# Performance work log

Hardware: AMD Instinct MI355X
Metric: run time of the kernel (lower is better)

The kernel has to match this reference:

```python
import math
import jax, jax.numpy as jnp
from jax import lax

D_MODEL = 1024
BATCH = 4
SEQ = 8192
DEPTH = 1

MIX_WIDTH = D_MODEL
SSD_WIDTH = MIX_WIDTH // 2
SSD_HEAD_DIM = 64
SSD_HEADS = SSD_WIDTH // SSD_HEAD_DIM
SSD_GROUPS = 2
SSD_HEADS_PER_GROUP = SSD_HEADS // SSD_GROUPS
D_STATE = 128
CONV_K = 5
CHUNK = 128
ATTN_WIDTH = MIX_WIDTH - SSD_WIDTH
HEAD_DIM = 64
ATTN_HEADS = ATTN_WIDTH // HEAD_DIM
ATTN_KV_HEADS = 2
Q_PER_KV = ATTN_HEADS // ATTN_KV_HEADS
WINDOW = 128
BLOCK = 128
ROPE_DIMS = HEAD_DIM // 4
ROPE_THETA = 500000.0
D_FF = 2816
N_MOD = 9
EPS = 1e-6
DT_MIN = 0.001
DT_MAX = 0.1
A_MIN = 1.0
A_MAX = 16.0

CONV_DIM = SSD_WIDTH + 2 * SSD_GROUPS * D_STATE
N_DT = 2 * SSD_HEADS
KV_WIDTH = ATTN_KV_HEADS * HEAD_DIM
S_Z = SSD_WIDTH
S_XBC = S_Z + CONV_DIM
S_DT = S_XBC + N_DT
S_Q = S_DT + ATTN_WIDTH
S_K = S_Q + KV_WIDTH
IN_WIDTH = S_K + KV_WIDTH


def _rms(t):
    tf = t.astype(jnp.float32)
    return tf * lax.rsqrt(jnp.mean(tf * tf, axis=-1, keepdims=True) + EPS)


def _ada_norm(h, gain, shift, scale):
    return _rms(h) * gain * (1.0 + scale) + shift


def _swiglu(u, wg, wu, wd):
    return (jax.nn.silu(u @ wg) * (u @ wu)) @ wd


def _ssd_chunked(xs, dt, a, bm, cm, strict):
    b_, s_, g, r, p = xs.shape
    n = bm.shape[-1]
    nc = s_ // CHUNK
    da = (dt * a).reshape(b_, nc, CHUNK, g, r)
    xdt = (xs * dt[..., None]).reshape(b_, nc, CHUNK, g, r, p)
    bc = bm.reshape(b_, nc, CHUNK, g, n)
    cc = cm.reshape(b_, nc, CHUNK, g, n)
    cs = jnp.cumsum(jnp.moveaxis(da, (1, 2), (3, 4)), axis=-1)
    seg = cs[..., :, None] - cs[..., None, :]
    mask = jnp.tril(jnp.ones((CHUNK, CHUNK), dtype=bool), k=-1 if strict else 0)
    lmat = jnp.exp(jnp.where(mask, seg, -jnp.inf))
    cb = jnp.einsum('bclgn,bcsgn->bgcls', cc, bc)
    y_diag = jnp.einsum('bgcls,bgrcls,bcsgrp->bclgrp', cb, lmat, xdt)
    decay_states = jnp.exp(cs[..., -1:] - cs)
    states = jnp.einsum('bclgn,bgrcl,bclgrp->bcgrpn', bc, decay_states, xdt)
    chunk_decay = jnp.exp(cs[..., -1])

    def step(hstate, inp):
        st, dec = inp
        return hstate * dec[..., None, None] + st, hstate

    h0 = jnp.zeros((b_, g, r, p, n), jnp.float32)
    _, h_in = lax.scan(step, h0, (jnp.moveaxis(states, 1, 0), jnp.moveaxis(chunk_decay, -1, 0)))
    h_in = jnp.moveaxis(h_in, 0, 1)
    y_off = jnp.einsum('bclgn,bcgrpn,bgrcl->bclgrp', cc, h_in, jnp.exp(cs))
    return (y_diag + y_off).reshape(b_, s_, g, r, p)


def _partial_rope(t, positions):
    half = ROPE_DIMS // 2
    inv = ROPE_THETA ** (-jnp.arange(half, dtype=jnp.float32) * 2.0 / ROPE_DIMS)
    ang = positions.astype(jnp.float32)[:, :, None, None] * inv
    cos, sin = jnp.cos(ang), jnp.sin(ang)
    t1, t2, rest = t[..., :half], t[..., half:ROPE_DIMS], t[..., ROPE_DIMS:]
    return jnp.concatenate([t1 * cos - t2 * sin, t2 * cos + t1 * sin, rest], axis=-1)


def _window_attention(q, k, v, sink_logit):
    b_, s_ = q.shape[:2]
    nb = s_ // BLOCK
    qb = q.reshape(b_, nb, BLOCK, ATTN_KV_HEADS, Q_PER_KV, HEAD_DIM)

    def band(t):
        tp = jnp.pad(t, ((0, 0), (BLOCK, BLOCK), (0, 0), (0, 0)))
        tp = tp.reshape(b_, nb + 2, BLOCK, ATTN_KV_HEADS, HEAD_DIM)
        return jnp.concatenate([tp[:, :-2], tp[:, 1:-1], tp[:, 2:]], axis=2)

    kb, vb = band(k), band(v)
    scores = jnp.einsum('bnqkgd,bnjkd->bnkgqj', qb, kb) * (HEAD_DIM ** -0.5)
    qi = jnp.arange(nb)[:, None] * BLOCK + jnp.arange(BLOCK)[None, :]
    kj = jnp.arange(nb)[:, None] * BLOCK - BLOCK + jnp.arange(3 * BLOCK)[None, :]
    valid = (jnp.abs(qi[:, :, None] - kj[:, None, :]) <= WINDOW) & ((kj >= 0) & (kj < s_))[:, None, :]
    scores = jnp.where(valid[None, :, None, None], scores.astype(jnp.float32), -jnp.inf)
    sink = sink_logit.astype(jnp.float32).reshape(ATTN_KV_HEADS, Q_PER_KV)[:, :, None, None]
    m = jnp.maximum(jnp.max(scores, axis=-1, keepdims=True), sink)
    pr = jnp.exp(scores - m)
    denom = jnp.sum(pr, axis=-1, keepdims=True) + jnp.exp(sink - m)
    out = jnp.einsum('bnkgqj,bnjkd->bnqkgd', pr / denom, vb)
    return out.reshape(b_, s_, ATTN_WIDTH)


def _token_mix(u, positions, w_in, conv_w, conv_b, dt_bias, a_log, d_skip, ssd_norm_w,
               q_norm_w, k_norm_w, sink_logit, w_out):
    b_, s_, _ = u.shape
    proj = u @ w_in
    z, xbc, dt_raw, q, k, v = jnp.split(proj, [S_Z, S_XBC, S_DT, S_Q, S_K], axis=-1)
    pad = CONV_K // 2
    xbc = lax.conv_general_dilated(xbc, conv_w.astype(xbc.dtype)[:, None, :], (1,), [(pad, pad)],
                                   dimension_numbers=('NWC', 'WIO', 'NWC'),
                                   feature_group_count=CONV_DIM) + conv_b
    xbc = jax.nn.silu(xbc)
    xs, bm, cm = jnp.split(xbc, [SSD_WIDTH, SSD_WIDTH + SSD_GROUPS * D_STATE], axis=-1)
    xs = xs.reshape(b_, s_, SSD_GROUPS, SSD_HEADS_PER_GROUP, SSD_HEAD_DIM)
    bm = bm.reshape(b_, s_, SSD_GROUPS, D_STATE)
    cm = cm.reshape(b_, s_, SSD_GROUPS, D_STATE)
    dt = jax.nn.softplus(dt_raw.reshape(b_, s_, 2, SSD_GROUPS, SSD_HEADS_PER_GROUP)
                         + dt_bias.reshape(2, SSD_GROUPS, SSD_HEADS_PER_GROUP))
    a = -jnp.exp(a_log.astype(jnp.float32)).reshape(2, SSD_GROUPS, SSD_HEADS_PER_GROUP)
    y_fwd = _ssd_chunked(xs, dt[:, :, 0], a[0], bm, cm, strict=False)
    flip = lambda t: jnp.flip(t, axis=1)
    y_bwd = flip(_ssd_chunked(flip(xs), flip(dt[:, :, 1]), a[1], flip(bm), flip(cm), strict=True))
    y = y_fwd + y_bwd + xs * d_skip.reshape(SSD_GROUPS, SSD_HEADS_PER_GROUP)[:, :, None]
    y = y.reshape(b_, s_, SSD_WIDTH) * jax.nn.silu(z)
    y_ssd = _rms(y) * ssd_norm_w
    q = q.reshape(b_, s_, ATTN_HEADS, HEAD_DIM)
    k = k.reshape(b_, s_, ATTN_KV_HEADS, HEAD_DIM)
    v = v.reshape(b_, s_, ATTN_KV_HEADS, HEAD_DIM)
    q = _partial_rope(_rms(q) * q_norm_w, positions)
    k = _partial_rope(_rms(k) * k_norm_w, positions)
    q = q.reshape(b_, s_, ATTN_KV_HEADS, Q_PER_KV, HEAD_DIM)
    y_attn = _window_attention(q, k, v, sink_logit)
    return jnp.concatenate([y_ssd, y_attn], axis=-1) @ w_out


def setup_inputs(seed: int = 0) -> dict:
    key = jax.random.key(seed)
    ks = jax.random.split(key, 24)
    f32 = jnp.float32
    L = DEPTH

    def nrm(k, shape, s):
        return jax.random.normal(k, shape, f32) * s

    x = nrm(ks[0], (BATCH, SEQ, D_MODEL), 1.0)
    c = nrm(ks[1], (BATCH, D_MODEL), 1.0)
    positions = jnp.tile(jnp.arange(SEQ, dtype=jnp.int32)[None, :], (BATCH, 1))
    w_ada = nrm(ks[2], (L, D_MODEL, N_MOD * D_MODEL), 0.5 * D_MODEL ** -0.5)
    b_ada = nrm(ks[3], (L, N_MOD * D_MODEL), 0.01)
    norm_ffn1 = 1.0 + nrm(ks[4], (L, D_MODEL), 0.01)
    ffn1_wg = nrm(ks[5], (L, D_MODEL, D_FF), D_MODEL ** -0.5)
    ffn1_wu = nrm(ks[6], (L, D_MODEL, D_FF), D_MODEL ** -0.5)
    ffn1_wd = nrm(ks[7], (L, D_FF, D_MODEL), D_FF ** -0.5)
    norm_mix = 1.0 + nrm(ks[8], (L, D_MODEL), 0.01)
    w_in = nrm(ks[9], (L, D_MODEL, IN_WIDTH), D_MODEL ** -0.5)
    conv_w = nrm(ks[10], (L, CONV_K, CONV_DIM), CONV_K ** -0.5)
    conv_b = nrm(ks[11], (L, CONV_DIM), 0.01)
    dt0 = jnp.exp(jax.random.uniform(ks[12], (L, 2, SSD_HEADS), f32, math.log(DT_MIN), math.log(DT_MAX)))
    dt_bias = dt0 + jnp.log(-jnp.expm1(-dt0))
    a_log = jnp.log(jax.random.uniform(ks[13], (L, 2, SSD_HEADS), f32, A_MIN, A_MAX))
    d_skip = 1.0 + nrm(ks[14], (L, SSD_HEADS), 0.01)
    ssd_norm_w = 1.0 + nrm(ks[15], (L, SSD_WIDTH), 0.01)
    q_norm_w = 1.0 + nrm(ks[16], (L, HEAD_DIM), 0.01)
    k_norm_w = 1.0 + nrm(ks[17], (L, HEAD_DIM), 0.01)
    sink_logit = nrm(ks[18], (L, ATTN_HEADS), 0.5)
    w_out = nrm(ks[19], (L, MIX_WIDTH, D_MODEL), MIX_WIDTH ** -0.5)
    norm_ffn2 = 1.0 + nrm(ks[20], (L, D_MODEL), 0.01)
    ffn2_wg = nrm(ks[21], (L, D_MODEL, D_FF), D_MODEL ** -0.5)
    ffn2_wu = nrm(ks[22], (L, D_MODEL, D_FF), D_MODEL ** -0.5)
    ffn2_wd = nrm(ks[23], (L, D_FF, D_MODEL), D_FF ** -0.5)
    return {"x": x, "c": c, "positions": positions, "w_ada": w_ada, "b_ada": b_ada,
            "norm_ffn1": norm_ffn1, "ffn1_wg": ffn1_wg, "ffn1_wu": ffn1_wu, "ffn1_wd": ffn1_wd,
            "norm_mix": norm_mix, "w_in": w_in, "conv_w": conv_w, "conv_b": conv_b,
            "dt_bias": dt_bias, "a_log": a_log, "d_skip": d_skip, "ssd_norm_w": ssd_norm_w,
            "q_norm_w": q_norm_w, "k_norm_w": k_norm_w, "sink_logit": sink_logit, "w_out": w_out,
            "norm_ffn2": norm_ffn2, "ffn2_wg": ffn2_wg, "ffn2_wu": ffn2_wu, "ffn2_wd": ffn2_wd}


def reference(x, c, positions, w_ada, b_ada, norm_ffn1, ffn1_wg, ffn1_wu, ffn1_wd, norm_mix,
              w_in, conv_w, conv_b, dt_bias, a_log, d_skip, ssd_norm_w, q_norm_w, k_norm_w,
              sink_logit, w_out, norm_ffn2, ffn2_wg, ffn2_wu, ffn2_wd):
    h = x.astype(jnp.float32)
    cs = jax.nn.silu(c.astype(jnp.float32))
    b_ = c.shape[0]
    for l in range(DEPTH):
        mod = (cs @ w_ada[l] + b_ada[l]).reshape(b_, N_MOD, 1, D_MODEL)
        sh1, sc1, g1, sh2, sc2, g2, sh3, sc3, g3 = [mod[:, i] for i in range(N_MOD)]
        h = h + 0.5 * (1.0 + g1) * _swiglu(_ada_norm(h, norm_ffn1[l], sh1, sc1),
                                           ffn1_wg[l], ffn1_wu[l], ffn1_wd[l])
        u = _ada_norm(h, norm_mix[l], sh2, sc2)
        h = h + (1.0 + g2) * _token_mix(u, positions, w_in[l], conv_w[l], conv_b[l], dt_bias[l],
                                        a_log[l], d_skip[l], ssd_norm_w[l], q_norm_w[l],
                                        k_norm_w[l], sink_logit[l], w_out[l])
        h = h + 0.5 * (1.0 + g3) * _swiglu(_ada_norm(h, norm_ffn2[l], sh3, sc3),
                                           ffn2_wg[l], ffn2_wu[l], ffn2_wd[l])
    return h.astype(x.dtype)
```

## Files before the change

### kernel.hip

```cpp
#include <hip/hip_runtime.h>
#include <hip/hip_cooperative_groups.h>
#include <cstdio>
#include <cstdint>
namespace cg = cooperative_groups;
namespace pg8 {
#define PG8_LAS __attribute__((address_space(3)))
typedef unsigned short bf16_t;
typedef short bf16x8 __attribute__((ext_vector_type(8)));
typedef float f32x4 __attribute__((ext_vector_type(4)));
typedef unsigned u32x4 __attribute__((ext_vector_type(4)));
constexpr int BM = 256, BK = 64, HALF = 128, HTB = HALF * BK * 2  , STAGE_BYTES = 8 * HTB, NXCD = 8, WGM = 2;

__host__ __device__ __forceinline__ int lds_byte(int r, int c) { const int st = (r >> 4) * 2 + (c >> 5), rr = r & 15, cc = c & 31, ob = rr * 64 + cc * 2; return st * 1024 + (ob ^ (((ob >> 9) & 1) << 5)); }
__host__ __device__ __forceinline__ void stage_rc(int b, int& R, int& C) { const int st = b / 1024, sb = b % 1024, swz = sb ^ (((sb >> 9) & 1) << 5); R = (st >> 1) * 16 + swz / 64; C = (st & 1) * 32 + (swz % 64) / 2; }
__host__ __device__ __forceinline__ int perm32(int rho) { const int n = rho >> 4, i = rho & 15; return 8 * (i >> 2) + 4 * n + (i & 3); }

struct Unit { int pm, pn; };
struct Gemm { const bf16_t* A; const bf16_t* Bt; int M, N, K; size_t bstep; int pmb; };

struct StaticOrder {
    int nM, nN, nwg, G, c, wgm;
    __host__ __device__ void init(int M, int N, int G_, int c_, int wgm_ = WGM) { nM = M / BM; nN = N / BM; nwg = nM * nN; G = G_; c = c_; wgm = wgm_; }
    __host__ __device__ bool next(int i, Unit& u) const {
        const long L = (long)i * G + c; if (L >= nwg) return false;
        int wgid = (int)L; { const int q = nwg / NXCD, r = nwg % NXCD, xcd = wgid % NXCD, off = wgid / NXCD; wgid = (xcd < r ? xcd * (q + 1) : r * (q + 1) + (xcd - r) * q) + off; }
        const int nig = wgm * nN, gid = wgid / nig, fm = gid * wgm, gsz = (nM - fm) < wgm ? (nM - fm) : wgm;
        u.pm = fm + ((wgid % nig) % gsz); u.pn = (wgid % nig) / gsz; return true;
    }
    __device__ __forceinline__ void a_ready(const Unit&) const {}
    __device__ __forceinline__ void done(const Unit&) const {}
};

__device__ __forceinline__ unsigned cvt_pk_bf16(float lo, float hi) { unsigned r; asm volatile("v_cvt_pk_bf16_f32 %0, %1, %2" : "=v"(r) : "v"(lo), "v"(hi)); return r; }
template <class Epi, class Sched, bool ALIGN_EPI = false, bool SP2 = false>
__device__ __forceinline__ void gemm_phase(PG8_LAS unsigned char* lds, const Gemm g, const Sched& S, const Epi& E) {
    const int tid = threadIdx.x, wid = __builtin_amdgcn_readfirstlane(tid >> 6), lane = tid & 63, wr = wid >> 2, wc = wid & 3, fr = lane & 15, fq = lane >> 4;
    const int K = g.K, nt = K / BK;
    unsigned voffA[2], voffB[2];
#pragma unroll
    for (int i = 0; i < 2; ++i) { int R, C; stage_rc(tid * 16 + i * 8192, R, C); const int Rb = Epi::PERM ? ((R & ~31) + perm32(R & 31)) : R;
        voffA[i] = (unsigned)(R * K + C) * 2u; voffB[i] = (unsigned)(Rb * K + C) * 2u; }
    const size_t kstep = (size_t)(BK * 2);
    const size_t hstep = (size_t)HALF * K * 2;
    const size_t tstep = 2 * hstep;
    const unsigned ldsw = (unsigned)wid * 1024u;
    const int aoff = lds_byte(wr * 64 + fr, fq * 8), boff = lds_byte(wc * 32 + fr, fq * 8);
#define PG8_SA(b, h) (((b) * 2 + (h)) * HTB)
#define PG8_SB(b, h) ((4 + (b) * 2 + (h)) * HTB)
#define PG8_STAGE(bufoff, gbase, voff) do { _Pragma("unroll") for (int _i = 0; _i < 2; ++_i) \
        __builtin_amdgcn_global_load_lds((const unsigned*)((const char*)(gbase) + (voff)[_i]), (PG8_LAS unsigned*)(lds + (bufoff) + ldsw + _i * 8192), 16, 0, 0); } while (0)
#define PG8_LDA(dst, b, h) do { _Pragma("unroll") for (int m = 0; m < 4; ++m) _Pragma("unroll") for (int k = 0; k < 2; ++k) dst[m][k] = *(const PG8_LAS bf16x8*)(lds + PG8_SA(b, h) + aoff + m * 2048 + k * 1024); } while (0)
#define PG8_LDB(dst, b, h) do { _Pragma("unroll") for (int n = 0; n < 2; ++n) _Pragma("unroll") for (int k = 0; k < 2; ++k) dst[n][k] = *(const PG8_LAS bf16x8*)(lds + PG8_SB(b, h) + boff + n * 2048 + k * 1024); } while (0)
#define PG8_MMA(ai, bj, At, Bt) do { __builtin_amdgcn_s_setprio(1); _Pragma("unroll") for (int m = 0; m < 4; ++m) _Pragma("unroll") for (int n = 0; n < 2; ++n) _Pragma("unroll") for (int k = 0; k < 2; ++k) \
        acc[ai][bj][m][n] = __builtin_amdgcn_mfma_f32_16x16x32_bf16(Bt[n][k], At[m][k], acc[ai][bj][m][n], 0, 0, 0); __builtin_amdgcn_s_setprio(0); } while (0)
#define PG8_WAIT_V(n) asm volatile("s_waitcnt vmcnt(" #n ")" ::: "memory")
#define PG8_WAIT_L(n) asm volatile("s_waitcnt lgkmcnt(" #n ")" ::: "memory")
#define PG8_BAR __builtin_amdgcn_s_barrier()
#define PG8_SCHED __builtin_amdgcn_sched_barrier(0)
    Unit cur, nxt; int ui = 0;
    if (!S.next(0, cur)) return;
    f32x4 acc[2][2][4][2];
#pragma unroll
    for (int a = 0; a < 2; ++a)
#pragma unroll
        for (int b = 0; b < 2; ++b)
#pragma unroll
            for (int m = 0; m < 4; ++m)
#pragma unroll
                for (int n = 0; n < 2; ++n) acc[a][b][m][n] = (f32x4){0.f, 0.f, 0.f, 0.f};
    bf16x8 At[4][2], B0[2][2], B1[2][2];
    const char* cA = (const char*)g.A + (size_t)cur.pm * tstep; const char* cB = (const char*)g.Bt + (size_t)cur.pn * tstep + (size_t)(cur.pm / g.pmb) * g.bstep;
    S.a_ready(cur);
    if constexpr (SP2) {
        PG8_STAGE(PG8_SB(0, 0), cB, voffB); PG8_STAGE(PG8_SB(0, 1), cB + hstep, voffB); PG8_STAGE(PG8_SA(0, 0), cA, voffA); PG8_STAGE(PG8_SA(0, 1), cA + hstep, voffA);
        if (wr == 1) PG8_BAR;
        PG8_WAIT_V(2); PG8_BAR;
        PG8_STAGE(PG8_SB(1, 0), cB + kstep, voffB); PG8_STAGE(PG8_SA(1, 0), cA + kstep, voffA); PG8_STAGE(PG8_SB(1, 1), cB + hstep + kstep, voffB);
        PG8_WAIT_V(6); PG8_BAR;
    } else {
        PG8_STAGE(PG8_SB(0, 0), cB, voffB); PG8_STAGE(PG8_SA(0, 0), cA, voffA); PG8_STAGE(PG8_SB(0, 1), cB + hstep, voffB); PG8_STAGE(PG8_SA(0, 1), cA + hstep, voffA);
        if (wr == 1) PG8_BAR;
        PG8_WAIT_V(4); PG8_BAR;
        PG8_STAGE(PG8_SB(1, 0), cB + kstep, voffB); PG8_STAGE(PG8_SA(1, 0), cA + kstep, voffA); PG8_STAGE(PG8_SB(1, 1), cB + hstep + kstep, voffB);
        PG8_WAIT_V(6); PG8_BAR;
    }
    for (;;) {
        const bool has_next = S.next(ui + 1, nxt);
        const char* nA = has_next ? (const char*)g.A + (size_t)nxt.pm * tstep : cA; const char* nB = has_next ? (const char*)g.Bt + (size_t)nxt.pn * tstep + (size_t)(nxt.pm / g.pmb) * g.bstep : cB;
        for (int t = 0; t < nt; t += 2) {
            const bool last = (t == nt - 2);
            const char* a1 = cA + (size_t)(t + 1) * kstep;
            const char* a2 = last ? nA : cA + (size_t)(t + 2) * kstep; const char* b2 = last ? nB : cB + (size_t)(t + 2) * kstep;
            const char* a3 = a2 + kstep; const char* b3 = b2 + kstep;
            if (last && has_next) S.a_ready(nxt);
            if constexpr (SP2) {
            PG8_LDB(B0, 0, 0); PG8_LDB(B1, 0, 1); PG8_SCHED; PG8_LDA(At, 0, 0); PG8_STAGE(PG8_SA(1, 1), a1 + hstep, voffA);
            PG8_WAIT_V(8); PG8_WAIT_L(0); PG8_BAR; PG8_MMA(0, 0, At, B0); PG8_MMA(0, 1, At, B1); PG8_BAR; PG8_SCHED;
            PG8_LDA(At, 0, 1); PG8_STAGE(PG8_SB(0, 0), b2, voffB); PG8_STAGE(PG8_SB(0, 1), b2 + hstep, voffB); PG8_STAGE(PG8_SA(0, 0), a2, voffA);
            PG8_WAIT_V(8); PG8_WAIT_L(0); PG8_BAR; PG8_MMA(1, 0, At, B0); PG8_MMA(1, 1, At, B1); PG8_BAR; PG8_SCHED;
            PG8_LDB(B0, 1, 0); PG8_LDB(B1, 1, 1); PG8_SCHED; PG8_LDA(At, 1, 0); PG8_STAGE(PG8_SA(0, 1), a2 + hstep, voffA);
            PG8_WAIT_V(8); PG8_WAIT_L(0); PG8_BAR; PG8_MMA(0, 0, At, B0); PG8_MMA(0, 1, At, B1); PG8_BAR; PG8_SCHED;
            PG8_LDA(At, 1, 1); PG8_STAGE(PG8_SB(1, 0), b3, voffB); PG8_STAGE(PG8_SB(1, 1), b3 + hstep, voffB); PG8_STAGE(PG8_SA(1, 0), a3, voffA);
            PG8_WAIT_V(8); PG8_WAIT_L(0); PG8_BAR; PG8_MMA(1, 0, At, B0); PG8_MMA(1, 1, At, B1); PG8_BAR; PG8_SCHED;
            } else {
            PG8_LDB(B0, 0, 0); PG8_SCHED; PG8_LDA(At, 0, 0); PG8_STAGE(PG8_SA(1, 1), a1 + hstep, voffA);
            PG8_WAIT_L(8); PG8_BAR; PG8_WAIT_L(0); PG8_MMA(0, 0, At, B0); PG8_BAR; PG8_SCHED;
            PG8_LDB(B1, 0, 1); PG8_STAGE(PG8_SB(0, 0), b2, voffB);
            PG8_BAR; PG8_WAIT_L(0); PG8_MMA(0, 1, At, B1); PG8_BAR;
            PG8_LDA(At, 0, 1); PG8_STAGE(PG8_SA(0, 0), a2, voffA);
            PG8_BAR; PG8_WAIT_L(0); PG8_MMA(1, 0, At, B0); PG8_BAR; PG8_SCHED;
            PG8_STAGE(PG8_SB(0, 1), b2 + hstep, voffB);
            PG8_WAIT_V(6); PG8_BAR; PG8_MMA(1, 1, At, B1); PG8_BAR;
            PG8_LDB(B0, 1, 0); PG8_SCHED; PG8_LDA(At, 1, 0); PG8_STAGE(PG8_SA(0, 1), a2 + hstep, voffA);
            PG8_WAIT_L(8); PG8_BAR; PG8_WAIT_L(0); PG8_MMA(0, 0, At, B0); PG8_BAR; PG8_SCHED;
            PG8_LDB(B1, 1, 1); PG8_STAGE(PG8_SB(1, 0), b3, voffB);
            PG8_BAR; PG8_WAIT_L(0); PG8_MMA(0, 1, At, B1); PG8_BAR;
            PG8_LDA(At, 1, 1); PG8_STAGE(PG8_SA(1, 0), a3, voffA);
            PG8_BAR; PG8_WAIT_L(0); PG8_MMA(1, 0, At, B0); PG8_BAR; PG8_SCHED;
            PG8_STAGE(PG8_SB(1, 1), b3 + hstep, voffB);
            PG8_WAIT_V(6); PG8_BAR; PG8_MMA(1, 1, At, B1); PG8_BAR;
            }
        }
        if constexpr (ALIGN_EPI) { if (wr == 0) PG8_BAR; }
        if constexpr (!Epi::AFTER_DRAIN) { E(acc, cur, wr, wc, fr, fq); S.done(cur); }
        if (!has_next) break;
#pragma unroll
        for (int a = 0; a < 2; ++a)
#pragma unroll
            for (int b = 0; b < 2; ++b)
#pragma unroll
                for (int m = 0; m < 4; ++m)
#pragma unroll
                    for (int n = 0; n < 2; ++n) acc[a][b][m][n] = (f32x4){0.f, 0.f, 0.f, 0.f};
        cur = nxt; cA = nA; cB = nB; ++ui;
        if constexpr (ALIGN_EPI) { if (wr == 1) PG8_BAR; }
    }
    PG8_WAIT_V(0);
    if constexpr (!ALIGN_EPI) { if (wr == 0) PG8_BAR; }
    PG8_BAR;
    if constexpr (Epi::AFTER_DRAIN) { E.fused(acc, cur, wr, wc, fr, fq, lds, wid, lane); S.done(cur); }
#undef PG8_SA
#undef PG8_SB
#undef PG8_STAGE
#undef PG8_LDA
#undef PG8_LDB
#undef PG8_MMA
#undef PG8_WAIT_V
#undef PG8_WAIT_L
#undef PG8_BAR
#undef PG8_SCHED
}
typedef __bf16 bf16x2_t __attribute__((ext_vector_type(2))); typedef float f32x2 __attribute__((ext_vector_type(2)));
__device__ __forceinline__ unsigned pk2(float lo, float hi) { f32x2 v = {lo, hi}; bf16x2_t b = __builtin_convertvector(v, bf16x2_t); return __builtin_bit_cast(unsigned, b); }
__device__ __forceinline__ float silu_f(float v) { return v * __builtin_amdgcn_rcpf(1.0f + __expf(-v)); }
template <bool FUSED> struct EpiSwiGLU {
    static constexpr bool PERM = true, AFTER_DRAIN = false;
    bf16_t* O; const float* rssq; const float* sW; int ldc; int sw_bstride; int rows_per_batch;
    __device__ __forceinline__ void operator()(const f32x4 (&acc)[2][2][4][2], const Unit& u, int wr, int wc, int fr, int fq) const {
        const int row0 = u.pm * BM + wr * 64 + fr, col0 = u.pn * HALF + wc * 32 + 8 * fq;
        f32x4 sg[2], su[2];
        if (FUSED) { const float* sp = sW + (size_t)((u.pm * BM) / rows_per_batch) * sw_bstride + u.pn * BM + wc * 32 + 8 * fq;
            sg[0] = *(const f32x4*)sp; sg[1] = *(const f32x4*)(sp + 4); su[0] = *(const f32x4*)(sp + HALF); su[1] = *(const f32x4*)(sp + HALF + 4); }
#pragma unroll
        for (int ai = 0; ai < 2; ++ai)
#pragma unroll
            for (int m = 0; m < 4; ++m) { bf16_t* rowp = O + (size_t)(row0 + ai * HALF + m * 16) * ldc + col0;
                f32x4 g0 = acc[ai][0][m][0], g1 = acc[ai][0][m][1], u0 = acc[ai][1][m][0], u1 = acc[ai][1][m][1];
                if (FUSED) { const float rs = rsqrtf(rssq[row0 + ai * HALF + m * 16] * (1.f / 1024.f) + 1e-6f); g0 = g0 * rs + sg[0]; g1 = g1 * rs + sg[1]; u0 = u0 * rs + su[0]; u1 = u1 * rs + su[1]; }
                u32x4 w; w.x = pk2(silu_f(g0[0]) * u0[0], silu_f(g0[1]) * u0[1]); w.y = pk2(silu_f(g0[2]) * u0[2], silu_f(g0[3]) * u0[3]);
                w.z = pk2(silu_f(g1[0]) * u1[0], silu_f(g1[1]) * u1[1]); w.w = pk2(silu_f(g1[2]) * u1[2], silu_f(g1[3]) * u1[3]);
                *(u32x4*)rowp = w; }
    }
};
template <bool BASE_BF16, bool OUT_BF16, bool RS = false, bool SSQ = false> struct EpiResid {
    static constexpr bool PERM = true, AFTER_DRAIN = false;
    const void* base; void* out; const float* gate; const float* rssq; float* ossq; int ldc; int gate_bstride; int rows_per_batch; float coef; float rs_inv_n;
    __device__ __forceinline__ void operator()(const f32x4 (&acc)[2][2][4][2], const Unit& u, int wr, int wc, int fr, int fq) const {
        const int row0 = u.pm * BM + wr * 64 + fr, col0 = u.pn * BM + wc * 32 + 8 * fq;
        const float* gp = gate + (size_t)((u.pm * BM) / rows_per_batch) * gate_bstride + col0;
        f32x4 gv[2][2];
#pragma unroll
        for (int bj = 0; bj < 2; ++bj)
#pragma unroll
            for (int n = 0; n < 2; ++n) gv[bj][n] = (*(const f32x4*)(gp + bj * HALF + n * 4) + 1.0f) * coef;
        constexpr int GB = BASE_BF16 ? 4 : 2;
#pragma unroll
        for (int gb = 0; gb < 8; gb += GB) {
            u32x4 braw[GB][2][BASE_BF16 ? 1 : 2];
#pragma unroll
            for (int q = 0; q < GB; ++q) { const int ai = (gb + q) >> 2, m = (gb + q) & 3; const size_t off = (size_t)(row0 + ai * HALF + m * 16) * ldc + col0;
#pragma unroll
                for (int bj = 0; bj < 2; ++bj) {
                    if (BASE_BF16) braw[q][bj][0] = *(const u32x4*)((const bf16_t*)base + off + bj * HALF);
                    else { braw[q][bj][0] = *(const u32x4*)((const float*)base + off + bj * HALF); braw[q][bj][BASE_BF16 ? 0 : 1] = *(const u32x4*)((const float*)base + off + bj * HALF + 4); } } }
#pragma unroll
            for (int q = 0; q < GB; ++q) { const int ai = (gb + q) >> 2, m = (gb + q) & 3; const size_t off = (size_t)(row0 + ai * HALF + m * 16) * ldc + col0;
                float rsc = 1.0f; if (RS) rsc = rsqrtf(rssq[row0 + ai * HALF + m * 16] * rs_inv_n + 1e-6f);
                float sq = 0.f;
#pragma unroll
                for (int bj = 0; bj < 2; ++bj) {
                    f32x4 b0, b1;
                    if (BASE_BF16) { const u32x4 w = braw[q][bj][0];
                        b0 = (f32x4){__uint_as_float(w.x << 16), __uint_as_float(w.x & 0xffff0000u), __uint_as_float(w.y << 16), __uint_as_float(w.y & 0xffff0000u)};
                        b1 = (f32x4){__uint_as_float(w.z << 16), __uint_as_float(w.z & 0xffff0000u), __uint_as_float(w.w << 16), __uint_as_float(w.w & 0xffff0000u)}; }
                    else { b0 = __builtin_bit_cast(f32x4, braw[q][bj][0]); b1 = __builtin_bit_cast(f32x4, braw[q][bj][BASE_BF16 ? 0 : 1]); }
                    f32x4 a0 = acc[ai][bj][m][0], a1 = acc[ai][bj][m][1]; if (RS) { a0 = a0 * rsc; a1 = a1 * rsc; }
                    const f32x4 o0 = b0 + a0 * gv[bj][0], o1 = b1 + a1 * gv[bj][1];
                    if (SSQ) sq += (o0[0] * o0[0] + o0[1] * o0[1]) + (o0[2] * o0[2] + o0[3] * o0[3]) + (o1[0] * o1[0] + o1[1] * o1[1]) + (o1[2] * o1[2] + o1[3] * o1[3]);
                    if (OUT_BF16) { u32x4 w; w.x = pk2(o0[0], o0[1]); w.y = pk2(o0[2], o0[3]); w.z = pk2(o1[0], o1[1]); w.w = pk2(o1[2], o1[3]); *(u32x4*)((bf16_t*)out + off + bj * HALF) = w; }
                    else { *(f32x4*)((float*)out + off + bj * HALF) = o0; *(f32x4*)((float*)out + off + bj * HALF + 4) = o1; }
                }
                if (SSQ) { sq += __shfl_xor(sq, 16); sq += __shfl_xor(sq, 32); if (fq == 0) __hip_atomic_fetch_add(ossq + row0 + ai * HALF + m * 16, sq, __ATOMIC_RELAXED, __HIP_MEMORY_SCOPE_AGENT); }
            }
            asm volatile("" ::: "memory");
        }
    }
};
struct EpiProj {
    static constexpr bool PERM = true, AFTER_DRAIN = false;
    bf16_t* O; float* DT; const float* dt_bias; const float* rssq; const float* sW; int ldc; int nfull; int sw_bstride; int rows_per_batch;
    __device__ __forceinline__ void operator()(const f32x4 (&acc)[2][2][4][2], const Unit& u, int wr, int wc, int fr, int fq) const {
        const int row0 = u.pm * BM + wr * 64 + fr;
        const float* sp = sW + (size_t)((u.pm * BM) / rows_per_batch) * sw_bstride + u.pn * BM + wc * 32 + 8 * fq;
        if (u.pn < nfull) {
            const int col0 = u.pn * BM + wc * 32 + 8 * fq;
            f32x4 sv[2][2];
#pragma unroll
            for (int bj = 0; bj < 2; ++bj) { sv[bj][0] = *(const f32x4*)(sp + bj * HALF); sv[bj][1] = *(const f32x4*)(sp + bj * HALF + 4); }
#pragma unroll
            for (int ai = 0; ai < 2; ++ai)
#pragma unroll
                for (int m = 0; m < 4; ++m) { bf16_t* rowp = O + (size_t)(row0 + ai * HALF + m * 16) * ldc + col0;
                    const float rs = rsqrtf(rssq[row0 + ai * HALF + m * 16] * (1.f / 1024.f) + 1e-6f);
#pragma unroll
                    for (int bj = 0; bj < 2; ++bj) { const f32x4 v0 = acc[ai][bj][m][0] * rs + sv[bj][0], v1 = acc[ai][bj][m][1] * rs + sv[bj][1];
                        u32x4 w; w.x = pk2(v0[0], v0[1]); w.y = pk2(v0[2], v0[3]); w.z = pk2(v1[0], v1[1]); w.w = pk2(v1[2], v1[3]);
                        *(u32x4*)(rowp + bj * HALF) = w; } }
        } else if (wc == 0 && fq < 2) {
            const f32x4 b0 = *(const f32x4*)(dt_bias + 8 * fq) + *(const f32x4*)sp, b1 = *(const f32x4*)(dt_bias + 8 * fq + 4) + *(const f32x4*)(sp + 4);
#pragma unroll
            for (int ai = 0; ai < 2; ++ai)
#pragma unroll
                for (int m = 0; m < 4; ++m) { float* rowp = DT + (size_t)(row0 + ai * HALF + m * 16) * 16 + 8 * fq;
                    const float rs = rsqrtf(rssq[row0 + ai * HALF + m * 16] * (1.f / 1024.f) + 1e-6f);
                    f32x4 v0 = acc[ai][0][m][0] * rs + b0, v1 = acc[ai][0][m][1] * rs + b1;
#pragma unroll
                    for (int j = 0; j < 4; ++j) { v0[j] = v0[j] > 20.f ? v0[j] : log1pf(__expf(v0[j])); v1[j] = v1[j] > 20.f ? v1[j] : log1pf(__expf(v1[j])); }
                    *(f32x4*)rowp = v0; *(f32x4*)(rowp + 4) = v1; }
        }
    }
};
struct EpiNull { static constexpr bool PERM = true, AFTER_DRAIN = false; float* sink;
    __device__ __forceinline__ void operator()(const f32x4 (&acc)[2][2][4][2], const Unit& u, int wr, int wc, int fr, int fq) const {
        f32x4 s = {0.f, 0.f, 0.f, 0.f};
#pragma unroll
        for (int ai = 0; ai < 2; ++ai)
#pragma unroll
            for (int bj = 0; bj < 2; ++bj)
#pragma unroll
                for (int m = 0; m < 4; ++m)
#pragma unroll
                    for (int n = 0; n < 2; ++n) s += acc[ai][bj][m][n];
        if (s[0] + s[1] + s[2] + s[3] == 123.456f) sink[0] = s[0]; }
};
}
#define GAS __attribute__((address_space(1)))
#define LAS __attribute__((address_space(3)))
typedef unsigned short bf16;
typedef unsigned v4u __attribute__((ext_vector_type(4)));
typedef unsigned v2u __attribute__((ext_vector_type(2)));
typedef float f32x4 __attribute__((ext_vector_type(4)));
typedef float f32x16 __attribute__((ext_vector_type(16)));
typedef short bf16x8 __attribute__((ext_vector_type(8)));
typedef short s16x4 __attribute__((ext_vector_type(4)));
typedef short v4i16_t __attribute__((ext_vector_type(4)));
using pg8::pk2; using pg8::silu_f;

constexpr int NWAVES = 8, NTHR = 512;
constexpr int D = 1024, BATCH = 4, SEQ = 8192, M = BATCH * SEQ;
constexpr int DFF = 2816, NGU = 2 * DFF;
constexpr int NPROJ = 2304, NPROJ_PAD = 2560, IN_WIDTH = 2320;
constexpr int PZ = 0, PXBC = 512, PQ = 1536, PK = 2048, PV = 2176;
constexpr int NCHUNK = 64, CH = 128;
constexpr int NMOD = 9 * D;
constexpr float EPS = 1e-6f;
constexpr float LOG2E = 1.4426950408889634f;
constexpr float QSCALE = 0.125f * LOG2E;

constexpr size_t MiB = 1u << 20;
constexpr size_t WS_CTL = 0, CTL_ZERO_BYTES = 1 * MiB;
constexpr size_t CTL_MOD = 65536, CTL_BAR = 16384, CTL_SSQ = 262144, CTL_RSSQ1 = 393216, CTL_RSSQ2 = 524288, CTL_SW2 = 655360, CTL_SW3 = 720896;
constexpr size_t WS_WGU1 = 2 * MiB, WS_WD1 = 13 * MiB, WS_WIN = 19 * MiB, WS_WOUT = 24 * MiB, WS_WGU2 = 26 * MiB, WS_WD2 = 37 * MiB;
constexpr size_t WS_DT = 43 * MiB, WS_CD = 45 * MiB;
constexpr size_t WS_U = 48 * MiB;
constexpr size_t WS_H = 112 * MiB;
constexpr size_t WS_WINB = 288 * MiB;
constexpr size_t WS_WGU2B = 308 * MiB;
constexpr size_t WS_X1 = 416 * MiB;
constexpr size_t WS_END = 480 * MiB;

constexpr int XS_PITCH = 528, BS_PITCH = 272, KV_PITCH = 144;
constexpr int L_XS = 0, L_BS = 128 * XS_PITCH, L_CS = L_BS + 128 * BS_PITCH, L_ARR = L_CS + 128 * BS_PITCH, L_END = L_ARR + 8192;
constexpr int LDS_BYTES = 152 * 1024;
static_assert(L_END + 64 <= LDS_BYTES && pg8::STAGE_BYTES <= LDS_BYTES, "LDS map");

struct Frame { LAS unsigned char* lds; int tid, lane, wave, vcu, G; };

__device__ __forceinline__ float bf_lo(unsigned w) { return __uint_as_float(w << 16); }
__device__ __forceinline__ float bf_hi(unsigned w) { return __uint_as_float(w & 0xffff0000u); }
__device__ __forceinline__ float wave_sum(float v) {
#pragma unroll
    for (int o = 1; o < 64; o <<= 1) v += __shfl_xor(v, o);
    return v;
}
#define LDS_WAIT() asm volatile("s_waitcnt lgkmcnt(0)" ::: "memory")
__device__ __forceinline__ f32x16 mfma32(bf16x8 a, bf16x8 b, f32x16 c) { return __builtin_amdgcn_mfma_f32_32x32x16_bf16(a, b, c, 0, 0, 0); }
__device__ __forceinline__ int crow(int reg, int h) { return (reg & 3) + 8 * (reg >> 2) + 4 * h; }
__device__ __forceinline__ bf16x8 frag_row(const LAS unsigned char* base, int pitch, int mn0, int k0, int lane) {
    return *(const LAS bf16x8*)(base + (mn0 + (lane & 31)) * pitch + (k0 + 8 * (lane >> 5)) * 2);
}
__device__ __forceinline__ s16x4 ds_tr(const LAS unsigned char* p) { return __builtin_bit_cast(s16x4, __builtin_amdgcn_ds_read_tr16_b64_v4i16((LAS v4i16_t*)p)); }
__device__ __forceinline__ bf16x8 frag_tr(const LAS unsigned char* base, int pitch, int kA, int kB, int mn0, int lane) {
    const int q4 = (lane & 15) >> 2, cb = (mn0 + 16 * ((lane >> 4) & 1) + 4 * (lane & 3)) * 2;
    const s16x4 a = ds_tr(base + (kA + q4) * pitch + cb), b = ds_tr(base + (kB + q4) * pitch + cb);
    bf16x8 r; r[0] = a[0]; r[1] = a[1]; r[2] = a[2]; r[3] = a[3]; r[4] = b[0]; r[5] = b[1]; r[6] = b[2]; r[7] = b[3]; return r;
}
__device__ __forceinline__ int perm_row(int m, int t) { return 32 * ((m >> 2) & 1) + 16 * t + 4 * (m >> 3) + (m & 3); }
__device__ __forceinline__ bf16x8 frag_tr_perm(const LAS unsigned char* base, int pitch, int kA, int kB, int mn_base, int t, int lane) {
    const int q4 = (lane & 15) >> 2, cb = (mn_base + 32 * (lane & 1) + 16 * t + 8 * ((lane >> 4) & 1) + 4 * ((lane >> 1) & 1)) * 2;
    const s16x4 a = ds_tr(base + (kA + q4) * pitch + cb), b2 = ds_tr(base + (kB + q4) * pitch + cb);
    bf16x8 r; r[0] = a[0]; r[1] = a[1]; r[2] = a[2]; r[3] = a[3]; r[4] = b2[0]; r[5] = b2[1]; r[6] = b2[2]; r[7] = b2[3]; return r;
}
__device__ __forceinline__ bf16x8 pack_step(const f32x16& x, int s) {
    v4u p; p.x = pk2(x[8 * s], x[8 * s + 1]); p.y = pk2(x[8 * s + 2], x[8 * s + 3]); p.z = pk2(x[8 * s + 4], x[8 * s + 5]); p.w = pk2(x[8 * s + 6], x[8 * s + 7]);
    return __builtin_bit_cast(bf16x8, p);
}

template <int MAP> __device__ __forceinline__ int map_row(int n) {
    if (MAP == 1) return 256 * (n >> 7) + (n & 127);
    if (MAP == 2) return 256 * (n >> 7) + 128 + (n & 127);
    if (MAP == 3) { if (n < 1536) return n; if (n < 1552) return NPROJ + (n - 1536); return n - 16; }
    return n;
}
template <int MAP>
__device__ __forceinline__ void transpose_item(const float* W, int K, int N, bf16* WT, LAS float* scr, int item, int lane) {
    const int nblk = (N + 31) / 32, kb = item / nblk, nb = item % nblk, k0 = 64 * kb, n0 = 32 * nb;
    const int nn = n0 + (lane & 31);
#pragma unroll
    for (int i = 0; i < 32; ++i) { const int kk = 2 * i + (lane >> 5); scr[kk * 33 + (lane & 31)] = nn < N ? W[(size_t)(k0 + kk) * N + nn] : 0.f; }
    LDS_WAIT(); asm volatile("" ::: "memory");
    const int c = lane & 7;
#pragma unroll
    for (int j = 0; j < 4; ++j) { const int n = (lane >> 3) + 8 * j; const LAS float* s = scr + (8 * c) * 33 + n;
        v4u o; o.x = pk2(s[0 * 33], s[1 * 33]); o.y = pk2(s[2 * 33], s[3 * 33]); o.z = pk2(s[4 * 33], s[5 * 33]); o.w = pk2(s[6 * 33], s[7 * 33]);
        if (n0 + n < N) *(v4u*)(WT + (size_t)map_row<MAP>(n0 + n) * K + k0 + 8 * c) = o; }
    LDS_WAIT(); asm volatile("" ::: "memory");
}
struct P0Args { const float *wg1, *wu1, *wd1, *wout, *wd2, *c, *wada, *bada; bf16 *WGU1, *WD1, *WOUT, *WD2; float* mod; };
__device__ __forceinline__ void p0_prologue(const Frame& F, const P0Args& A) {
    LAS float* scr = (LAS float*)(F.lds + F.wave * 16384);
    const int gw = F.vcu * NWAVES + F.wave, NGW = F.G * NWAVES;
    constexpr int I_GU = (D / 64) * (DFF / 32), I_D = (DFF / 64) * (D / 32), I_O = (D / 64) * (D / 32);
    constexpr int NITEMS = 2 * I_GU + 2 * I_D + I_O;
    for (int it = gw; it < NITEMS; it += NGW) {
        int r = it;
        if (r < I_GU) { transpose_item<1>(A.wg1, D, DFF, A.WGU1, scr, r, F.lane); continue; } r -= I_GU;
        if (r < I_GU) { transpose_item<2>(A.wu1, D, DFF, A.WGU1, scr, r, F.lane); continue; } r -= I_GU;
        if (r < I_D)  { transpose_item<0>(A.wd1, DFF, D, A.WD1, scr, r, F.lane); continue; } r -= I_D;
        if (r < I_D)  { transpose_item<0>(A.wd2, DFF, D, A.WD2, scr, r, F.lane); continue; } r -= I_D;
        transpose_item<0>(A.wout, D, D, A.WOUT, scr, r, F.lane);
    }
    constexpr int NCG = NMOD / 64, NKS = D / 64;
    for (int it = gw; it < NCG * NKS; it += NGW) {
        const int cgp = it % NCG, ks = it / NCG, n = cgp * 64 + F.lane, k0 = ks * 64;
        float s[4], acc[4] = {0.f, 0.f, 0.f, 0.f};
#pragma unroll
        for (int b = 0; b < 4; ++b) s[b] = silu_f(A.c[b * D + k0 + F.lane]);
        const float* wp = A.wada + (size_t)k0 * NMOD + n;
#pragma unroll 32
        for (int kk = 0; kk < 64; ++kk) { const float w = wp[(size_t)kk * NMOD];
#pragma unroll
            for (int b = 0; b < 4; ++b) acc[b] += w * __uint_as_float(__builtin_amdgcn_readlane(__float_as_uint(s[b]), kk)); }
        const float bias = ks == 0 ? A.bada[n] : 0.f;
#pragma unroll
        for (int b = 0; b < 4; ++b) __hip_atomic_fetch_add(A.mod + b * NMOD + n, acc[b] + bias, __ATOMIC_RELAXED, __HIP_MEMORY_SCOPE_AGENT);
    }
}

template <int MAP>
__device__ __forceinline__ void scale_item(const float* W, int K, int N, bf16* WB, size_t copy_stride, const float* gain, const float* mod, int i_shift, int i_scale, float* sW, int sw_stride, LAS float* scr, int item, int lane) {
    const int nblk = (N + 31) / 32, kb = item / nblk, nb = item % nblk, k0 = 64 * kb, n0 = 32 * nb;
    const int nn = n0 + (lane & 31);
#pragma unroll
    for (int i = 0; i < 32; ++i) { const int kk = 2 * i + (lane >> 5); scr[kk * 33 + (lane & 31)] = nn < N ? W[(size_t)(k0 + kk) * N + nn] : 0.f; }
    float gsv[4], shv[4];
    { const float gn = gain[k0 + lane];
#pragma unroll
      for (int b = 0; b < 4; ++b) { gsv[b] = gn * (1.0f + mod[b * NMOD + i_scale * D + k0 + lane]); shv[b] = mod[b * NMOD + i_shift * D + k0 + lane]; } }
    LDS_WAIT(); asm volatile("" ::: "memory");
    { float acc[4] = {0.f, 0.f, 0.f, 0.f};
#pragma unroll 16
      for (int kk = 0; kk < 64; ++kk) { const float w = scr[kk * 33 + (lane & 31)];
#pragma unroll
          for (int b = 0; b < 4; ++b) acc[b] += w * __uint_as_float(__builtin_amdgcn_readlane(__float_as_uint(shv[b]), kk)); }
      if (lane < 32 && nn < N) {
#pragma unroll
          for (int b = 0; b < 4; ++b) __hip_atomic_fetch_add(sW + b * sw_stride + map_row<MAP>(nn), acc[b], __ATOMIC_RELAXED, __HIP_MEMORY_SCOPE_AGENT); } }
    const int c = lane & 7;
#pragma unroll
    for (int b = 0; b < 4; ++b) {
        float gk[8];
#pragma unroll
        for (int jj = 0; jj < 8; ++jj) gk[jj] = __shfl(gsv[b], 8 * c + jj);
#pragma unroll
        for (int j = 0; j < 4; ++j) { const int n = (lane >> 3) + 8 * j; const LAS float* s = scr + (8 * c) * 33 + n;
            v4u o; o.x = pk2(s[0 * 33] * gk[0], s[1 * 33] * gk[1]); o.y = pk2(s[2 * 33] * gk[2], s[3 * 33] * gk[3]); o.z = pk2(s[4 * 33] * gk[4], s[5 * 33] * gk[5]); o.w = pk2(s[6 * 33] * gk[6], s[7 * 33] * gk[7]);
            if (n0 + n < N) *(v4u*)(WB + b * copy_stride + (size_t)map_row<MAP>(n0 + n) * K + k0 + 8 * c) = o; }
    }
    LDS_WAIT(); asm volatile("" ::: "memory");
}
struct PrepArgs { const float *win, *wg2, *wu2, *gain2, *gain3, *mod; bf16 *WINB, *WGU2B; float *sW2, *sW3; };
__device__ __forceinline__ void prep_phase(const Frame& F, const PrepArgs& A) {
    LAS float* scr = (LAS float*)(F.lds + F.wave * 16384);
    const int gw = F.vcu * NWAVES + F.wave, NGW = F.G * NWAVES;
    constexpr int I_GU = (D / 64) * (DFF / 32), I_IN = (D / 64) * ((IN_WIDTH + 31) / 32);
    for (int it = gw; it < 2 * I_GU + I_IN; it += NGW) {
        int r = it;
        if (r < I_IN) { scale_item<3>(A.win, D, IN_WIDTH, A.WINB, (size_t)NPROJ_PAD * D, A.gain2, A.mod, 3, 4, A.sW2, NPROJ_PAD, scr, r, F.lane); continue; } r -= I_IN;
        if (r < I_GU) { scale_item<1>(A.wg2, D, DFF, A.WGU2B, (size_t)NGU * D, A.gain3, A.mod, 6, 7, A.sW3, NGU, scr, r, F.lane); continue; } r -= I_GU;
        scale_item<2>(A.wu2, D, DFF, A.WGU2B, (size_t)NGU * D, A.gain3, A.mod, 6, 7, A.sW3, NGU, scr, r, F.lane);
    }
    { const int gt = (F.vcu * NTHR + F.tid), NT = F.G * NTHR; v4u z = {0u, 0u, 0u, 0u}; constexpr int PER = (NPROJ_PAD - IN_WIDTH) * D / 8;
      for (int i = gt; i < 4 * PER; i += NT) { const int b = i / PER, j = i % PER; *(v4u*)(A.WINB + (size_t)b * NPROJ_PAD * D + (size_t)IN_WIDTH * D + (size_t)j * 8) = z; } }
}

template <bool IN_BF16>
__device__ __forceinline__ void norm_phase(const Frame& F, const void* xin_, const float* gain, const float* mod, int i_shift, int i_scale, bf16* U) {
    const int gw = F.vcu * NWAVES + F.wave, NGW = F.G * NWAVES;
    for (int m0 = gw * 16; m0 < M; m0 += NGW * 16) {
        const int b = m0 / SEQ;
        f32x4 gs[4], sh[4];
#pragma unroll
        for (int j = 0; j < 4; ++j) { const int col = 4 * F.lane + 256 * j;
            const f32x4 g = *(const f32x4*)(gain + col), sc = *(const f32x4*)(mod + b * NMOD + i_scale * D + col);
            gs[j] = g * (sc + 1.0f); sh[j] = *(const f32x4*)(mod + b * NMOD + i_shift * D + col); }
        for (int r4 = 0; r4 < 16; r4 += 4) {
            f32x4 v[4][4]; float s[4];
#pragma unroll
            for (int q = 0; q < 4; ++q) {
                if (IN_BF16) { const v2u* xr = (const v2u*)((const bf16*)xin_ + (size_t)(m0 + r4 + q) * D) + F.lane;
#pragma unroll
                    for (int j = 0; j < 4; ++j) { const v2u w = xr[64 * j]; v[q][j] = (f32x4){bf_lo(w.x), bf_hi(w.x), bf_lo(w.y), bf_hi(w.y)}; } }
                else { const f32x4* xr = (const f32x4*)((const float*)xin_ + (size_t)(m0 + r4 + q) * D) + F.lane;
#pragma unroll
                    for (int j = 0; j < 4; ++j) v[q][j] = xr[64 * j]; } }
#pragma unroll
            for (int q = 0; q < 4; ++q) { s[q] = 0.f;
#pragma unroll
                for (int j = 0; j < 4; ++j) s[q] += (v[q][j].x * v[q][j].x + v[q][j].y * v[q][j].y) + (v[q][j].z * v[q][j].z + v[q][j].w * v[q][j].w); }
#pragma unroll
            for (int o = 1; o < 64; o <<= 1) {
#pragma unroll
                for (int q = 0; q < 4; ++q) s[q] += __shfl_xor(s[q], o); }
#pragma unroll
            for (int q = 0; q < 4; ++q) {
                const float rstd = rsqrtf(s[q] * (1.f / D) + EPS);
                v2u* o8 = (v2u*)(U + (size_t)(m0 + r4 + q) * D) + F.lane;
#pragma unroll
                for (int j = 0; j < 4; ++j) { const f32x4 o = v[q][j] * rstd * gs[j] + sh[j]; v2u w; w.x = pk2(o.x, o.y); w.y = pk2(o.z, o.w); o8[64 * j] = w; }
            }
        }
    }
}
typedef GAS unsigned gu32;
#define RLX_AGENT __ATOMIC_RELAXED, __HIP_MEMORY_SCOPE_AGENT
#define XB_TMO      128
#define XB_XCNT(j)  (256  + 64 * (j))
#define XB_XSUB(j)  (1280 + 64 * (j))
#define XB_XGEN(j)  (2304 + 64 * (j))
#define XB_TOP      3328
#define XB_TOPGEN   3392
#define XCD_BAR_WORDS 3456
#define XB_SPIN_CAP (1u << 18)

__device__ __forceinline__ unsigned xb_ld(unsigned* p)              { return __hip_atomic_load(p, __ATOMIC_RELAXED, __HIP_MEMORY_SCOPE_AGENT); }
__device__ __forceinline__ unsigned xb_add(unsigned* p, unsigned v) { return __hip_atomic_fetch_add(p, v, __ATOMIC_RELAXED, __HIP_MEMORY_SCOPE_AGENT); }
__device__ __forceinline__ unsigned xb_xcc_id() { return (unsigned)__builtin_amdgcn_s_getreg((3 << 11) | 20) & 0xFu; }
#define XB_SPIN(cond, bar) do { unsigned _sp = 0; while (cond) { __builtin_amdgcn_s_sleep(1); \
    if ((++_sp & 255u) == 0u) { if (xb_ld(&(bar)[XB_TMO])) break; if (_sp > XB_SPIN_CAP) { atomicAdd(&(bar)[XB_TMO], 1u); break; } } } } while (0)

struct XcdBarrier {
    unsigned* bar; unsigned x;
    volatile LAS unsigned* st;
};

__device__ __forceinline__ XcdBarrier xcd_barrier_post(unsigned* bar, volatile LAS unsigned* st) {
    XcdBarrier b; b.bar = bar; b.x = xb_xcc_id(); b.st = st;
    if (threadIdx.x == 0) (void)xb_add(&bar[XB_XCNT(b.x)], 1u);
    return b;
}
__device__ __forceinline__ void xcd_barrier_complete(unsigned* bar, unsigned x, unsigned& nloc, unsigned& nx) {
    const unsigned G = gridDim.x * gridDim.y * gridDim.z;
    unsigned sum, cnt, mine, sp = 0u;
    for (;;) {
        sum = 0u; cnt = 0u; mine = 0u;
#pragma unroll
        for (unsigned j = 0; j < 16; ++j) { const unsigned c = xb_ld(&bar[XB_XCNT(j)]); sum += c; cnt += (c > 0u) ? 1u : 0u; mine = (j == x) ? c : mine; }
        if (sum == G) break;
        __builtin_amdgcn_s_sleep(1);
        if ((++sp & 255u) == 0u) { if (xb_ld(&bar[XB_TMO])) break; if (sp > XB_SPIN_CAP) { atomicAdd(&bar[XB_TMO], 1u); break; } }
    }
    nloc = mine > 0u ? mine : 1u; nx = cnt > 0u ? cnt : 1u;
}

__device__ __forceinline__ void xcd_barrier(const XcdBarrier& b) {
    asm volatile("s_waitcnt vmcnt(0)" ::: "memory");
    __syncthreads();
    if (threadIdx.x == 0) {
        unsigned* bar = b.bar;
        __builtin_amdgcn_s_waitcnt(0);
        unsigned nloc = b.st[0], nx = b.st[1];
        if (nloc == 0u) { xcd_barrier_complete(bar, b.x, nloc, nx); b.st[0] = nloc; b.st[1] = nx; }
        const unsigned old = xb_add(&bar[XB_XSUB(b.x)], 1u);
        const unsigned gen = old / nloc;
        if (old + 1u == (gen + 1u) * nloc) {
            __builtin_amdgcn_fence(__ATOMIC_RELEASE, "agent");
            asm volatile("s_waitcnt vmcnt(0)" ::: "memory");
            const unsigned og = xb_add(&bar[XB_TOP], 1u);
            const unsigned tg = og / nx;
            if (og + 1u == (tg + 1u) * nx) xb_add(&bar[XB_TOPGEN], 1u);
            else XB_SPIN(xb_ld(&bar[XB_TOPGEN]) == tg, bar);
            __builtin_amdgcn_fence(__ATOMIC_ACQUIRE, "agent");
            xb_add(&bar[XB_XGEN(b.x)], 1u);
            asm volatile("s_waitcnt vmcnt(0)" ::: "memory");
        } else {
            XB_SPIN(xb_ld(&bar[XB_XGEN(b.x)]) == gen, bar);
            __builtin_amdgcn_fence(__ATOMIC_ACQUIRE, "agent");
            asm volatile("s_waitcnt vmcnt(0)" ::: "memory");
        }
    }
    __syncthreads();
}
struct ConvArgs { bf16* P; bf16* XBC; const float *conv_w, *conv_b, *qnw, *knw; const int* pos; };
__device__ __forceinline__ void cvt8(const v4u r, float (&f)[8]) { f[0] = bf_lo(r.x); f[1] = bf_hi(r.x); f[2] = bf_lo(r.y); f[3] = bf_hi(r.y); f[4] = bf_lo(r.z); f[5] = bf_hi(r.z); f[6] = bf_lo(r.w); f[7] = bf_hi(r.w); }
__device__ __forceinline__ void conv_phase(const Frame& F, const ConvArgs& A) {
    for (int item = F.vcu; item < BATCH * NCHUNK; item += F.G) {
        const int b = item / NCHUNK, c = item % NCHUNK;
        const size_t rowb = (size_t)b * SEQ;
        {
            const int cg8 = F.tid & 127, ch = cg8 * 8;
            float w[5][8], bias[8];
#pragma unroll
            for (int k = 0; k < 5; ++k) { const f32x4 a = *(const f32x4*)(A.conv_w + k * 1024 + ch), d = *(const f32x4*)(A.conv_w + k * 1024 + ch + 4);
                w[k][0] = a.x; w[k][1] = a.y; w[k][2] = a.z; w[k][3] = a.w; w[k][4] = d.x; w[k][5] = d.y; w[k][6] = d.z; w[k][7] = d.w; }
            { const f32x4 a = *(const f32x4*)(A.conv_b + ch), d = *(const f32x4*)(A.conv_b + ch + 4); bias[0] = a.x; bias[1] = a.y; bias[2] = a.z; bias[3] = a.w; bias[4] = d.x; bias[5] = d.y; bias[6] = d.z; bias[7] = d.w; }
#pragma unroll 1
            for (int it = 0; it < 4; ++it) {
                const int t0 = c * CH + ((F.tid >> 7) + 4 * it) * 8;
                v4u rows[12];
#pragma unroll
                for (int j = 0; j < 12; ++j) { const int t = t0 - 2 + j; rows[j] = (v4u){0u, 0u, 0u, 0u}; if (t >= 0 && t < SEQ) rows[j] = *(const v4u*)(A.P + (rowb + t) * NPROJ + PXBC + ch); }
#pragma unroll
                for (int i = 0; i < 8; ++i) {
                    float f0[8], f1[8], f2[8], f3[8], f4[8], o[8];
                    cvt8(rows[i], f0); cvt8(rows[i + 1], f1); cvt8(rows[i + 2], f2); cvt8(rows[i + 3], f3); cvt8(rows[i + 4], f4);
#pragma unroll
                    for (int j = 0; j < 8; ++j) { const float v = bias[j] + w[0][j] * f0[j] + w[1][j] * f1[j] + w[2][j] * f2[j] + w[3][j] * f3[j] + w[4][j] * f4[j]; o[j] = silu_f(v); }
                    v4u ov; ov.x = pk2(o[0], o[1]); ov.y = pk2(o[2], o[3]); ov.z = pk2(o[4], o[5]); ov.w = pk2(o[6], o[7]);
                    *(v4u*)(A.XBC + (rowb + t0 + i) * 1024 + ch) = ov;
                }
            }
        }
#pragma unroll 1
        for (int it4 = 0; it4 < 2; ++it4) {
            v4u raw[10];
#pragma unroll
            for (int u = 0; u < 10; ++u) { const int sidx = F.tid + NTHR * (10 * it4 + u), tok = sidx / 80, slot = sidx % 80; raw[u] = *(const v4u*)(A.P + (rowb + c * CH + tok) * NPROJ + PQ + slot * 8); }
#pragma unroll
            for (int u = 0; u < 10; ++u) {
                const int sidx = F.tid + NTHR * (10 * it4 + u), tok = sidx / 80, slot = sidx % 80, head = slot >> 3, part = slot & 7;
                const int t = c * CH + tok;
                bf16* p = A.P + (rowb + t) * NPROJ + PQ + slot * 8;
                float v[8]; cvt8(raw[u], v);
                float ss = 0.f;
#pragma unroll
                for (int j = 0; j < 8; ++j) ss += v[j] * v[j];
                ss += __shfl_xor(ss, 1); ss += __shfl_xor(ss, 2); ss += __shfl_xor(ss, 4);
                const float rstd = rsqrtf(ss * (1.f / 64.f) + EPS);
                const float* nw = (head < 8 ? A.qnw : A.knw) + part * 8;
                const f32x4 w0 = *(const f32x4*)nw, w1 = *(const f32x4*)(nw + 4);
                v[0] *= rstd * w0.x; v[1] *= rstd * w0.y; v[2] *= rstd * w0.z; v[3] *= rstd * w0.w; v[4] *= rstd * w1.x; v[5] *= rstd * w1.y; v[6] *= rstd * w1.z; v[7] *= rstd * w1.w;
                float oth[8];
#pragma unroll
                for (int j = 0; j < 8; ++j) oth[j] = __shfl_xor(v[j], 1);
                if (part < 2) {
                    const float posf = (float)A.pos[rowb + t];
                    const float sgn = part == 0 ? -1.f : 1.f;
                    const float inv[8] = {1.0f, 0.19392274f, 0.03760603f, 0.0072926646f, 0.0014142136f, 0.00027424819f, 5.3182957e-05f, 1.0313385e-05f};
#pragma unroll
                    for (int j = 0; j < 8; ++j) {
                        const float ang = posf * inv[j];
                        const float nrev = rintf(ang * 0.15915494309189535f);
                        float rr = fmaf(-nrev, 6.2831855f, ang); rr = fmaf(-nrev, -1.7484555e-7f, rr);
                        const float sn = __sinf(rr), cs = __cosf(rr);
                        v[j] = v[j] * cs + sgn * oth[j] * sn;
                    }
                }
                const float sc = head < 8 ? QSCALE : 1.0f;
                v4u ov; ov.x = pk2(v[0] * sc, v[1] * sc); ov.y = pk2(v[2] * sc, v[3] * sc); ov.z = pk2(v[4] * sc, v[5] * sc); ov.w = pk2(v[6] * sc, v[7] * sc);
                *(v4u*)p = ov;
            }
        }
    }
}
template <int NCOL>
__device__ __forceinline__ void stage_load(const Frame& F, v4u* tmp, const bf16* src, size_t row0, int src_pitch, int col0) {
    constexpr int CPR = NCOL / 8, PER = 128 * CPR / NTHR;
#pragma unroll
    for (int j = 0; j < PER; ++j) { const int i = F.tid + NTHR * j, r = i / CPR, cc = i % CPR; tmp[j] = *(const v4u*)(src + (row0 + r) * src_pitch + col0 + cc * 8); }
}
template <int NCOL>
__device__ __forceinline__ void stage_store(const Frame& F, const v4u* tmp, LAS unsigned char* dst, int dst_pitch) {
    constexpr int CPR = NCOL / 8, PER = 128 * CPR / NTHR;
#pragma unroll
    for (int j = 0; j < PER; ++j) { const int i = F.tid + NTHR * j, r = i / CPR, cc = i % CPR; *(LAS v4u*)(dst + r * dst_pitch + cc * 16) = tmp[j]; }
}
__device__ __forceinline__ void scan128(float& lo, float& hi, float& total, int lane) {
#pragma unroll
    for (int o = 1; o < 64; o <<= 1) { const float a = __shfl_up(lo, o), b2 = __shfl_up(hi, o); if (lane >= o) { lo += a; hi += b2; } }
    const float tl = __shfl(lo, 63); hi += tl; total = __shfl(hi, 63);
}
struct SsdArgs { const bf16* P; const bf16* XBC; const float* DT; const float *a_log, *d_skip, *ssd_nw; bf16* ST; float* CD; bf16* Y; float* ssq; };

__device__ __forceinline__ void ssd_states_phase(const Frame& F, const SsdArgs& A) {
    LAS unsigned char* Xs = F.lds + L_XS; LAS unsigned char* Bs = F.lds + L_BS; LAS float* wts = (LAS float*)(F.lds + L_ARR);
    const int lane = F.lane, h5 = lane >> 5;
    for (int item = F.vcu; item < BATCH * NCHUNK * 2; item += F.G) {
        const int g = item / (BATCH * NCHUNK), bc = item % (BATCH * NCHUNK), b = bc / NCHUNK, c = bc % NCHUNK;
        const size_t row0 = (size_t)b * SEQ + (size_t)c * CH;
        __syncthreads();
        const int hh = F.wave & 3, dir = F.wave >> 2, h = 4 * g + hh;
        const float dt0 = A.DT[(row0 + lane) * 16 + dir * 8 + h], dt1 = A.DT[(row0 + 64 + lane) * 16 + dir * 8 + h];
        {
            v4u tx[8], tb[4];
            stage_load<256>(F, tx, A.XBC, row0, 1024, g * 256); stage_load<128>(F, tb, A.XBC, row0, 1024, 512 + g * 128);
            stage_store<256>(F, tx, Xs, XS_PITCH); stage_store<128>(F, tb, Bs, BS_PITCH);
        }
        {
            const float a = -__expf(A.a_log[dir * 8 + h]);
            const float da0 = dt0 * a, da1 = dt1 * a;
            float p0 = da0, p1 = da1, tot; scan128(p0, p1, tot, lane);
            float w0, w1;
            if (dir == 0) { w0 = __expf(tot - p0) * dt0; w1 = __expf(tot - p1) * dt1; }
            else          { w0 = __expf(p0 - da0) * dt0; w1 = __expf(p1 - da1) * dt1; }
            wts[F.wave * 128 + lane] = w0; wts[F.wave * 128 + 64 + lane] = w1;
            if (lane == 0) A.CD[(bc * 2 + dir) * 8 + h] = __expf(tot);
        }
        __syncthreads();
        f32x16 acc[4][2];
#pragma unroll
        for (int nt = 0; nt < 4; ++nt)
#pragma unroll
            for (int pt = 0; pt < 2; ++pt)
#pragma unroll
                for (int r = 0; r < 16; ++r) acc[nt][pt][r] = 0.f;
#pragma unroll 2
        for (int ks = 0; ks < 8; ++ks) {
            const int s0 = 16 * ks + 8 * h5;
            const f32x4 wa = *(const LAS f32x4*)(wts + F.wave * 128 + s0), wb = *(const LAS f32x4*)(wts + F.wave * 128 + s0 + 4);
            const float wv[8] = {wa.x, wa.y, wa.z, wa.w, wb.x, wb.y, wb.z, wb.w};
            bf16x8 xb[2];
#pragma unroll
            for (int pt = 0; pt < 2; ++pt) {
                const bf16x8 raw = frag_tr(Xs, XS_PITCH, s0, s0 + 4, hh * 64 + 32 * pt, lane);
                v4u pk;
                pk.x = pk2(__uint_as_float(((unsigned)(unsigned short)raw[0]) << 16) * wv[0], __uint_as_float(((unsigned)(unsigned short)raw[1]) << 16) * wv[1]);
                pk.y = pk2(__uint_as_float(((unsigned)(unsigned short)raw[2]) << 16) * wv[2], __uint_as_float(((unsigned)(unsigned short)raw[3]) << 16) * wv[3]);
                pk.z = pk2(__uint_as_float(((unsigned)(unsigned short)raw[4]) << 16) * wv[4], __uint_as_float(((unsigned)(unsigned short)raw[5]) << 16) * wv[5]);
                pk.w = pk2(__uint_as_float(((unsigned)(unsigned short)raw[6]) << 16) * wv[6], __uint_as_float(((unsigned)(unsigned short)raw[7]) << 16) * wv[7]);
                xb[pt] = __builtin_bit_cast(bf16x8, pk);
            }
#pragma unroll
            for (int nt = 0; nt < 4; ++nt) {
                const bf16x8 bt = frag_tr_perm(Bs, BS_PITCH, s0, s0 + 4, 64 * (nt >> 1), nt & 1, lane);
#pragma unroll
                for (int pt = 0; pt < 2; ++pt) acc[nt][pt] = mfma32(bt, xb[pt], acc[nt][pt]);
            }
        }
        bf16* st = A.ST + ((size_t)((bc * 2 + dir) * 8 + h)) * 8192;
#pragma unroll
        for (int nt = 0; nt < 4; ++nt)
#pragma unroll
            for (int pt = 0; pt < 2; ++pt) { bf16* dst = st + (32 * pt + (lane & 31)) * 128 + 64 * (nt >> 1) + 32 * h5 + 16 * (nt & 1);
                v4u w0, w1; w0.x = pk2(acc[nt][pt][0], acc[nt][pt][1]); w0.y = pk2(acc[nt][pt][2], acc[nt][pt][3]); w0.z = pk2(acc[nt][pt][4], acc[nt][pt][5]); w0.w = pk2(acc[nt][pt][6], acc[nt][pt][7]);
                w1.x = pk2(acc[nt][pt][8], acc[nt][pt][9]); w1.y = pk2(acc[nt][pt][10], acc[nt][pt][11]); w1.z = pk2(acc[nt][pt][12], acc[nt][pt][13]); w1.w = pk2(acc[nt][pt][14], acc[nt][pt][15]);
                *(v4u*)dst = w0; *(v4u*)(dst + 8) = w1; }
    }
}

__device__ __forceinline__ void ssd_scan_phase(const Frame& F, const SsdArgs& A) {
    const int gt = F.vcu * NTHR + F.tid, NT = F.G * NTHR;
    for (int e = gt; e < BATCH * 2 * 8 * 64 * 32; e += NT) {
        const int n4 = e & 31, p = (e >> 5) & 63, h = (e >> 11) & 7, dir = (e >> 14) & 1, b = e >> 15;
        float st[4] = {0.f, 0.f, 0.f, 0.f};
        for (int c8 = 0; c8 < NCHUNK; c8 += 32) {
            v2u v[32]; float cd[32];
#pragma unroll
            for (int j = 0; j < 32; ++j) { const int c = dir == 0 ? (c8 + j) : (NCHUNK - 1 - c8 - j); const int bc = b * NCHUNK + c;
                v[j] = *(const v2u*)(A.ST + ((size_t)((bc * 2 + dir) * 8 + h)) * 8192 + p * 128 + 4 * n4); cd[j] = A.CD[(bc * 2 + dir) * 8 + h]; }
#pragma unroll
            for (int j = 0; j < 32; ++j) { const int c = dir == 0 ? (c8 + j) : (NCHUNK - 1 - c8 - j); const int bc = b * NCHUNK + c;
                v2u o; o.x = pk2(st[0], st[1]); o.y = pk2(st[2], st[3]);
                *(v2u*)(A.ST + ((size_t)((bc * 2 + dir) * 8 + h)) * 8192 + p * 128 + 4 * n4) = o;
                st[0] = st[0] * cd[j] + bf_lo(v[j].x); st[1] = st[1] * cd[j] + bf_hi(v[j].x); st[2] = st[2] * cd[j] + bf_lo(v[j].y); st[3] = st[3] * cd[j] + bf_hi(v[j].y); }
        }
    }
}
struct AttnArgs { const bf16* P; bf16* Y; const float* sink; const float *qnw, *knw; const float* ssq; };
__device__ __forceinline__ void attn_phase(const Frame& F, const AttnArgs& A) {
    LAS unsigned char* Ks = F.lds; LAS unsigned char* Vs = F.lds + 384 * KV_PITCH;
    const int lane = F.lane, h5 = lane >> 5, r32 = lane & 31;
    float mref;
    { float a = fabsf(A.qnw[lane]), b2 = fabsf(A.knw[lane]);
#pragma unroll
      for (int o = 1; o < 64; o <<= 1) { a = fmaxf(a, __shfl_xor(a, o)); b2 = fmaxf(b2, __shfl_xor(b2, o)); }
      mref = fminf(8.0f * LOG2E * a * b2 * 1.01f + 0.5f, 100.f); }
    v4u kt[6], vt[6];
    auto kv_fetch = [&](int item) {
        const int kvh = item / (BATCH * NCHUNK), bq = item % (BATCH * NCHUNK), b = bq / NCHUNK, qb = bq % NCHUNK; const size_t rowb = (size_t)b * SEQ;
#pragma unroll
        for (int jj = 0; jj < 6; ++jj) { const int i = F.tid + NTHR * jj, r = i >> 3, cc = i & 7, j = qb * 128 - 128 + r;
            kt[jj] = (v4u){0u, 0u, 0u, 0u}; vt[jj] = (v4u){0u, 0u, 0u, 0u};
            if (j >= 0 && j < SEQ) { const bf16* src = A.P + (rowb + j) * NPROJ + kvh * 64 + cc * 8; kt[jj] = *(const v4u*)(src + PK); vt[jj] = *(const v4u*)(src + PV); } }
    };
    if (F.vcu < BATCH * NCHUNK * 2) kv_fetch(F.vcu);
    for (int item = F.vcu; item < BATCH * NCHUNK * 2; item += F.G) {
        const int kvh = item / (BATCH * NCHUNK), bq = item % (BATCH * NCHUNK), b = bq / NCHUNK, qb = bq % NCHUNK;
        const size_t rowb = (size_t)b * SEQ;
        __syncthreads();
#pragma unroll
        for (int jj = 0; jj < 6; ++jj) { const int i = F.tid + NTHR * jj, r = i >> 3, cc = i & 7;
            *(LAS v4u*)(Ks + r * KV_PITCH + cc * 16) = kt[jj]; *(LAS v4u*)(Vs + r * KV_PITCH + cc * 16) = vt[jj]; }
        __syncthreads();
        if (item + F.G < BATCH * NCHUNK * 2) kv_fetch(item + F.G);
        const int hq = kvh * 4 + (F.wave & 3), qhalf = F.wave >> 2;
        const float sinkl = A.sink[hq] * LOG2E;
#pragma unroll 1
        for (int qt = 0; qt < 2; ++qt) {
            const int o = 64 * qhalf + 32 * qt;
            const int ir = o + r32;
            bf16x8 qf[4];
            { const bf16* qp = A.P + (rowb + qb * 128 + ir) * NPROJ + PQ + hq * 64 + 8 * h5;
#pragma unroll
              for (int kd = 0; kd < 4; ++kd) qf[kd] = *(const bf16x8*)(qp + 16 * kd); }
            float lsum = h5 == 0 ? __builtin_amdgcn_exp2f(sinkl - mref) : 0.0f;
            f32x16 oacc[2];
#pragma unroll
            for (int r = 0; r < 16; ++r) { oacc[0][r] = 0.f; oacc[1][r] = 0.f; }
#pragma unroll 1
            for (int ks = 0; ks < 6; ++ks) {
                const int kstart = -128 + 64 * ks;
                if (kstart > o + 31 + 128 || kstart + 63 < o - 128) continue;
                f32x16 st[2];
#pragma unroll
                for (int kt = 0; kt < 2; ++kt) {
#pragma unroll
                    for (int r = 0; r < 16; ++r) st[kt][r] = -mref;
#pragma unroll
                    for (int kd = 0; kd < 4; ++kd) st[kt] = mfma32(frag_row(Ks, KV_PITCH, 64 * ks + 32 * kt, 16 * kd, lane), qf[kd], st[kt]);
                }
                const bool interior = (kstart >= o + 31 - 128) && (kstart + 63 <= o + 128) && (qb * 128 + kstart >= 0) && (qb * 128 + kstart + 63 < SEQ);
                if (!interior) {
#pragma unroll
                    for (int kt = 0; kt < 2; ++kt)
#pragma unroll
                        for (int r = 0; r < 16; ++r) { const int jr = kstart + 32 * kt + crow(r, h5); const int dlt = ir - jr; const int jg = qb * 128 + jr;
                            const bool ok = dlt <= 128 && dlt >= -128 && jg >= 0 && jg < SEQ;
                            st[kt][r] = ok ? st[kt][r] : -1e30f; }
                }
                float ps = 0.f;
#pragma unroll
                for (int kt = 0; kt < 2; ++kt)
#pragma unroll
                    for (int r = 0; r < 16; ++r) { const float p = __builtin_amdgcn_exp2f(st[kt][r]); st[kt][r] = p; ps += p; }
                lsum += ps;
#pragma unroll
                for (int kt = 0; kt < 2; ++kt)
#pragma unroll
                    for (int s2 = 0; s2 < 2; ++s2) {
                        const bf16x8 pf = pack_step(st[kt], s2);
                        const int key0 = 64 * ks + 32 * kt + 16 * s2 + 4 * h5;
#pragma unroll
                        for (int dt = 0; dt < 2; ++dt) oacc[dt] = mfma32(frag_tr_perm(Vs, KV_PITCH, key0, key0 + 8, 0, dt, lane), pf, oacc[dt]);
                    }
            }
            lsum += __shfl_xor(lsum, 32);
            const float inv = sqrtf(__hip_atomic_load(A.ssq + rowb + qb * 128 + ir, __ATOMIC_RELAXED, __HIP_MEMORY_SCOPE_AGENT) * (1.f / 512.f) + EPS) / lsum;
            bf16* yp = A.Y + (rowb + qb * 128 + ir) * 1024 + 512 + hq * 64 + 32 * h5;
#pragma unroll
            for (int dt = 0; dt < 2; ++dt) {
                v4u w0, w1; w0.x = pk2(oacc[dt][0] * inv, oacc[dt][1] * inv); w0.y = pk2(oacc[dt][2] * inv, oacc[dt][3] * inv); w0.z = pk2(oacc[dt][4] * inv, oacc[dt][5] * inv); w0.w = pk2(oacc[dt][6] * inv, oacc[dt][7] * inv);
                w1.x = pk2(oacc[dt][8] * inv, oacc[dt][9] * inv); w1.y = pk2(oacc[dt][10] * inv, oacc[dt][11] * inv); w1.z = pk2(oacc[dt][12] * inv, oacc[dt][13] * inv); w1.w = pk2(oacc[dt][14] * inv, oacc[dt][15] * inv);
                *(v4u*)(yp + 16 * dt) = w0; *(v4u*)(yp + 16 * dt + 8) = w1; }
        }
    }
}
__device__ __forceinline__ void ssd_out_phase(const Frame& F, const SsdArgs& A) {
    LAS unsigned char* Xs = F.lds + L_XS; LAS unsigned char* Bs = F.lds + L_BS; LAS unsigned char* Cs = F.lds + L_CS;
    LAS float* arr = (LAS float*)(F.lds + L_ARR);
    const int lane = F.lane, h5 = lane >> 5, r32 = lane & 31;
    const int hh = F.wave & 3, lhalf = F.wave >> 2;
    for (int item = F.vcu; item < BATCH * NCHUNK * 2; item += F.G) {
        const int g = item / (BATCH * NCHUNK), bc = item % (BATCH * NCHUNK), b = bc / NCHUNK, c = bc % NCHUNK;
        const size_t row0 = (size_t)b * SEQ + (size_t)c * CH;
        const int h = 4 * g + hh;
        __syncthreads();
        {
            const int dir = F.wave >> 2;
            const float dt0 = A.DT[(row0 + lane) * 16 + dir * 8 + h], dt1 = A.DT[(row0 + 64 + lane) * 16 + dir * 8 + h];
            {
                v4u tx[8], tb[4], tc[4];
                stage_load<256>(F, tx, A.XBC, row0, 1024, g * 256); stage_load<128>(F, tb, A.XBC, row0, 1024, 512 + g * 128); stage_load<128>(F, tc, A.XBC, row0, 1024, 768 + g * 128);
                stage_store<256>(F, tx, Xs, XS_PITCH); stage_store<128>(F, tb, Bs, BS_PITCH); stage_store<128>(F, tc, Cs, BS_PITCH);
            }
            const float a = -__expf(A.a_log[dir * 8 + h]);
            const float da0 = dt0 * a, da1 = dt1 * a;
            float p0 = da0, p1 = da1, tot; scan128(p0, p1, tot, lane);
            LAS float* cs = arr + (2 * dir) * 512 + hh * 128; LAS float* dts = arr + (2 * dir + 1) * 512 + hh * 128;
            if (dir == 0) { cs[lane] = p0; cs[64 + lane] = p1; } else { cs[lane] = tot - p0 + da0; cs[64 + lane] = tot - p1 + da1; }
            dts[lane] = dt0; dts[64 + lane] = dt1;
        }
        __syncthreads();
        const float dsk = A.d_skip[h];
        const LAS float* csf = arr + hh * 128; const LAS float* dtf = arr + 512 + hh * 128; const LAS float* rsb = arr + 1024 + hh * 128; const LAS float* dtb = arr + 1536 + hh * 128;
#pragma unroll 1
        for (int lt2 = 0; lt2 < 2; ++lt2) {
            const int lt = 2 * lhalf + lt2, l = 32 * lt + r32;
            const float my_cs = csf[l], my_rs = rsb[l];
            const int ch0 = h * 64 + 32 * h5;
            v4u zz[4];
            { const bf16* zp = A.P + (row0 + l) * NPROJ + PZ + ch0;
#pragma unroll
              for (int q = 0; q < 4; ++q) zz[q] = *(const v4u*)(zp + 8 * q); }
            f32x16 yacc[2];
#pragma unroll
            for (int r = 0; r < 16; ++r) { yacc[0][r] = 0.f; yacc[1][r] = 0.f; }
            bf16x8 cf[8];
#pragma unroll
            for (int kn = 0; kn < 8; ++kn) cf[kn] = frag_row(Cs, BS_PITCH, 32 * lt, 16 * kn, lane);
#pragma unroll 1
            for (int st = 0; st < 4; ++st) {
                f32x16 cbt;
#pragma unroll
                for (int r = 0; r < 16; ++r) cbt[r] = 0.f;
#pragma unroll
                for (int kn = 0; kn < 8; ++kn) cbt = mfma32(frag_row(Bs, BS_PITCH, 32 * st, 16 * kn, lane), cf[kn], cbt);
#pragma unroll
                for (int g4 = 0; g4 < 4; ++g4) {
                    const int sb = 32 * st + 8 * g4 + 4 * h5;
                    const f32x4 c4 = *(const LAS f32x4*)(csf + sb), d4 = *(const LAS f32x4*)(dtf + sb), r4 = *(const LAS f32x4*)(rsb + sb), e4 = *(const LAS f32x4*)(dtb + sb);
#pragma unroll
                    for (int i = 0; i < 4; ++i) { const int s = sb + i; const bool fwd = s <= l;
                        const float e = fwd ? (my_cs - c4[i]) : (my_rs - r4[i]); const float dtv = fwd ? d4[i] : e4[i];
                        float mval = cbt[4 * g4 + i] * __expf(e) * dtv; if (s == l) mval += dsk; cbt[4 * g4 + i] = mval; }
                }
#pragma unroll
                for (int s2 = 0; s2 < 2; ++s2) {
                    const bf16x8 mf = pack_step(cbt, s2);
                    const int sA = 32 * st + 16 * s2 + 4 * h5;
#pragma unroll
                    for (int pt = 0; pt < 2; ++pt) yacc[pt] = mfma32(frag_tr_perm(Xs, XS_PITCH, sA, sA + 8, hh * 64, pt, lane), mf, yacc[pt]);
                }
            }
#pragma unroll 1
            for (int dir = 0; dir < 2; ++dir) {
                const bf16* stp = A.ST + ((size_t)((bc * 2 + dir) * 8 + h)) * 8192 + 8 * h5;
                bf16x8 sf[2][8];
#pragma unroll
                for (int pt = 0; pt < 2; ++pt)
#pragma unroll
                    for (int kn = 0; kn < 8; ++kn) sf[pt][kn] = *(const bf16x8*)(stp + perm_row(r32, pt) * 128 + 16 * kn);
                const float ef = __expf(dir == 0 ? my_cs : my_rs);
#pragma unroll
                for (int kn = 0; kn < 8; ++kn) {
                    const v4u cw = __builtin_bit_cast(v4u, cf[kn]);
                    v4u sw; sw.x = pk2(bf_lo(cw.x) * ef, bf_hi(cw.x) * ef); sw.y = pk2(bf_lo(cw.y) * ef, bf_hi(cw.y) * ef); sw.z = pk2(bf_lo(cw.z) * ef, bf_hi(cw.z) * ef); sw.w = pk2(bf_lo(cw.w) * ef, bf_hi(cw.w) * ef);
                    const bf16x8 cs8 = __builtin_bit_cast(bf16x8, sw);
#pragma unroll
                    for (int pt = 0; pt < 2; ++pt) yacc[pt] = mfma32(sf[pt][kn], cs8, yacc[pt]);
                }
            }
            {
                bf16* yp = A.Y + (row0 + l) * 1024 + ch0;
                float sq = 0.f;
#pragma unroll
                for (int q = 0; q < 4; ++q) {
                    const int pt = q >> 1, r0 = 8 * (q & 1);
                    const f32x4 nw0 = *(const f32x4*)(A.ssd_nw + ch0 + 8 * q), nw1 = *(const f32x4*)(A.ssd_nw + ch0 + 8 * q + 4);
                    float zf[8]; cvt8(zz[q], zf);
                    float y[8];
#pragma unroll
                    for (int i = 0; i < 8; ++i) { y[i] = yacc[pt][r0 + i] * silu_f(zf[i]); sq += y[i] * y[i]; }
                    v4u w; w.x = pk2(y[0] * nw0.x, y[1] * nw0.y); w.y = pk2(y[2] * nw0.z, y[3] * nw0.w); w.z = pk2(y[4] * nw1.x, y[5] * nw1.y); w.w = pk2(y[6] * nw1.z, y[7] * nw1.w);
                    *(v4u*)(yp + 8 * q) = w;
                }
                sq += __shfl_xor(sq, 32);
                if (h5 == 0) __hip_atomic_fetch_add(A.ssq + row0 + l, sq, __ATOMIC_RELAXED, __HIP_MEMORY_SCOPE_AGENT);
            }
        }
    }
}
#ifndef MK_ONE_LAUNCH
#define MK_ONE_LAUNCH 1
#endif
constexpr int NPHASE = 11;
struct Args { const float* in[25]; float* out; unsigned char* ws; int ph_lo, ph_hi; };
__global__ void __launch_bounds__(NTHR, 2) hybrid_fwd(Args args) {
    extern __shared__ __attribute__((aligned(16))) unsigned char lds_raw[];
    Frame F;
    F.lds = (LAS unsigned char*)lds_raw;
    F.tid = threadIdx.x; F.lane = F.tid & 63; F.wave = __builtin_amdgcn_readfirstlane(F.tid >> 6);
    F.G = gridDim.x; { const int bx = blockIdx.x; F.vcu = (F.G % 8 == 0) ? (bx % 8) * (F.G / 8) + bx / 8 : bx; }
    unsigned char* ws = args.ws;
    const float* x = args.in[0]; const float* cvec = args.in[1]; const int* pos = (const int*)args.in[2];
    const float *w_ada = args.in[3], *b_ada = args.in[4], *norm_ffn1 = args.in[5], *ffn1_wg = args.in[6], *ffn1_wu = args.in[7], *ffn1_wd = args.in[8], *norm_mix = args.in[9], *w_in = args.in[10];
    const float *conv_w = args.in[11], *conv_b = args.in[12], *dt_bias = args.in[13], *a_log = args.in[14], *d_skip = args.in[15], *ssd_nw = args.in[16], *qnw = args.in[17], *knw = args.in[18], *sink = args.in[19];
    const float *w_out = args.in[20], *norm_ffn2 = args.in[21], *ffn2_wg = args.in[22], *ffn2_wu = args.in[23], *ffn2_wd = args.in[24];
    float* out = args.out;
    float* mod = (float*)(ws + WS_CTL + CTL_MOD);
    bf16 *WGU1 = (bf16*)(ws + WS_WGU1), *WD1 = (bf16*)(ws + WS_WD1), *WINB = (bf16*)(ws + WS_WINB), *WOUT = (bf16*)(ws + WS_WOUT), *WGU2B = (bf16*)(ws + WS_WGU2B), *WD2 = (bf16*)(ws + WS_WD2);
    float* DT = (float*)(ws + WS_DT); float* CD = (float*)(ws + WS_CD); float* ssq = (float*)(ws + WS_CTL + CTL_SSQ); float* rssq1 = (float*)(ws + WS_CTL + CTL_RSSQ1); float* rssq2 = (float*)(ws + WS_CTL + CTL_RSSQ2); float* sW2 = (float*)(ws + WS_CTL + CTL_SW2); float* sW3 = (float*)(ws + WS_CTL + CTL_SW3);
    bf16 *U = (bf16*)(ws + WS_U), *H = (bf16*)(ws + WS_H), *P = (bf16*)(ws + WS_H), *XBC = (bf16*)out, *ST = (bf16*)out + (size_t)M * 1024, *X1 = (bf16*)(ws + WS_X1);
    const int lo = args.ph_lo, hi = args.ph_hi;
    cg::grid_group grid = cg::this_grid();
    volatile LAS unsigned* xbst = (volatile LAS unsigned*)(F.lds + L_END);
    if (F.tid < 2) xbst[F.tid] = 0u;
    __syncthreads();
    XcdBarrier bar; bar.bar = (unsigned*)(ws + WS_CTL + CTL_BAR); bar.x = 0; bar.st = xbst;
    if (hi - lo > 1) bar = xcd_barrier_post((unsigned*)(ws + WS_CTL + CTL_BAR), xbst);
#ifndef PHM
#define PHM 0xffff
#endif
#ifndef WGM_N4
#define WGM_N4 2
#endif
#ifndef EPI_ALIGN
#define EPI_ALIGN true
#endif
#ifndef DUPM
#define DUPM 0
#endif
#define IN(k) (((PHM >> (k)) & 1) && lo <= (k) && (k) < hi)
#define SEAM(k) do { if (IN(k) && IN((k) + 1)) xcd_barrier(bar); } while (0)
#define DUP(k) (((DUPM >> (k)) & 1) != 0)
#define PHASE(k, ...) if (IN(k)) { __VA_ARGS__; if (DUP(k)) { xcd_barrier(bar); __VA_ARGS__; } } SEAM(k);
    if (lo > hi) grid.sync();
    PHASE(0, { P0Args A{ffn1_wg, ffn1_wu, ffn1_wd, w_out, ffn2_wd, cvec, w_ada, b_ada, WGU1, WD1, WOUT, WD2, mod}; p0_prologue(F, A); })
    PHASE(1, { norm_phase<false>(F, x, norm_ffn1, mod, 0, 1, U); PrepArgs A{w_in, ffn2_wg, ffn2_wu, norm_mix, norm_ffn2, mod, WINB, WGU2B, sW2, sW3}; prep_phase(F, A); })
    PHASE(2, { pg8::Gemm g{U, WGU1, M, NGU, D, 0, 1 << 30}; pg8::StaticOrder S; S.init(M, NGU, F.G, (int)blockIdx.x); pg8::EpiSwiGLU<false> E{H, nullptr, nullptr, DFF, 0, SEQ};
        pg8::gemm_phase<pg8::EpiSwiGLU<false>, pg8::StaticOrder, true, true>(F.lds, g, S, E); })
    PHASE(3, { pg8::Gemm g{H, WD1, M, D, DFF, 0, 1 << 30}; pg8::StaticOrder S; S.init(M, D, F.G, (int)blockIdx.x, WGM_N4); pg8::EpiResid<false, true, false, true> E{x, X1, mod + 2 * D, nullptr, rssq1, D, NMOD, SEQ, 0.5f, 0.f};
        pg8::gemm_phase<pg8::EpiResid<false, true, false, true>, pg8::StaticOrder, EPI_ALIGN, true>(F.lds, g, S, E); })
    PHASE(4, { pg8::Gemm g{X1, WINB, M, NPROJ_PAD, D, (size_t)NPROJ_PAD * D * 2, SEQ / 256}; pg8::StaticOrder S; S.init(M, NPROJ_PAD, F.G, (int)blockIdx.x); pg8::EpiProj E{P, DT, dt_bias, rssq1, sW2, NPROJ, NPROJ / 256, NPROJ_PAD, SEQ};
        pg8::gemm_phase<pg8::EpiProj, pg8::StaticOrder, true, true>(F.lds, g, S, E); })
    PHASE(5, { ConvArgs A{P, XBC, conv_w, conv_b, qnw, knw, pos}; conv_phase(F, A); if (F.G != BATCH * NCHUNK) xcd_barrier(bar); else __syncthreads();
               SsdArgs B{P, XBC, DT, a_log, d_skip, ssd_nw, ST, CD, U, ssq}; ssd_states_phase(F, B); })
    PHASE(6, { SsdArgs A{P, XBC, DT, a_log, d_skip, ssd_nw, ST, CD, U, ssq}; ssd_scan_phase(F, A); })
    PHASE(7, { SsdArgs A{P, XBC, DT, a_log, d_skip, ssd_nw, ST, CD, U, ssq}; ssd_out_phase(F, A); if (F.G != BATCH * NCHUNK) xcd_barrier(bar); else __syncthreads();
               AttnArgs B{P, U, sink, qnw, knw, ssq}; attn_phase(F, B); })
    PHASE(8, { pg8::Gemm g{U, WOUT, M, D, D, 0, 1 << 30}; pg8::StaticOrder S; S.init(M, D, F.G, (int)blockIdx.x, WGM_N4); pg8::EpiResid<true, true, true, true> E{X1, X1, mod + 5 * D, ssq, rssq2, D, NMOD, SEQ, 1.0f, 1.f / 512.f};
        pg8::gemm_phase<pg8::EpiResid<true, true, true, true>, pg8::StaticOrder, EPI_ALIGN, true>(F.lds, g, S, E); })
    PHASE(9, { pg8::Gemm g{X1, WGU2B, M, NGU, D, (size_t)NGU * D * 2, SEQ / 256}; pg8::StaticOrder S; S.init(M, NGU, F.G, (int)blockIdx.x); pg8::EpiSwiGLU<true> E{H, rssq2, sW3, DFF, NGU, SEQ};
        pg8::gemm_phase<pg8::EpiSwiGLU<true>, pg8::StaticOrder, true, true>(F.lds, g, S, E); })
    PHASE(10, { pg8::Gemm g{H, WD2, M, D, DFF, 0, 1 << 30}; pg8::StaticOrder S; S.init(M, D, F.G, (int)blockIdx.x, WGM_N4); pg8::EpiResid<true, false> E{X1, out, mod + 8 * D, nullptr, nullptr, D, NMOD, SEQ, 0.5f, 0.f};
        pg8::gemm_phase<pg8::EpiResid<true, false>, pg8::StaticOrder, EPI_ALIGN, true>(F.lds, g, S, E); })
#undef IN
#undef SEAM
}

extern "C" void kernel_launch(void* const* d_in, const int* in_sizes, int n_in, void* d_out, int out_size, void* d_ws, size_t ws_size, hipStream_t stream) {
    static int grid = 0;
    if (grid == 0) {
        if (n_in != 25 || in_sizes[0] != M * D || out_size != M * D || ws_size < WS_END) { fprintf(stderr, "kernel_launch: unexpected shapes (n_in %d, in0 %d, out %d, ws %zu)\n", n_in, n_in > 0 ? in_sizes[0] : -1, out_size, ws_size); grid = -1; return; }
        int dev = 0, cus = 0, per_cu = 0;
        if (hipGetDevice(&dev) != hipSuccess || hipDeviceGetAttribute(&cus, hipDeviceAttributeMultiprocessorCount, dev) != hipSuccess) { grid = -1; return; }
        if (hipFuncSetAttribute((const void*)hybrid_fwd, hipFuncAttributeMaxDynamicSharedMemorySize, LDS_BYTES) != hipSuccess) { fprintf(stderr, "kernel_launch: hipFuncSetAttribute failed\n"); grid = -1; return; }
        if (hipOccupancyMaxActiveBlocksPerMultiprocessor(&per_cu, (const void*)hybrid_fwd, NTHR, LDS_BYTES) != hipSuccess || per_cu < 1) { fprintf(stderr, "kernel_launch: occupancy query says %d\n", per_cu); per_cu = 1; }
        (void)hipGetLastError();
        grid = cus * per_cu;
        if (grid > 256) grid = 256;
    }
    if (grid < 0) return;
    if (hipMemsetAsync((char*)d_ws + WS_CTL, 0, CTL_ZERO_BYTES, stream) != hipSuccess) { fprintf(stderr, "kernel_launch: memset failed\n"); return; }
    Args a{};
    for (int i = 0; i < 25; ++i) a.in[i] = (const float*)d_in[i];
    a.out = (float*)d_out; a.ws = (unsigned char*)d_ws;
#if MK_ONE_LAUNCH
    a.ph_lo = 0; a.ph_hi = NPHASE;
    void* kargs[] = {&a};
    hipError_t e = hipLaunchCooperativeKernel((const void*)hybrid_fwd, dim3(grid), dim3(NTHR), kargs, LDS_BYTES, stream);
    if (e != hipSuccess) fprintf(stderr, "kernel_launch: cooperative launch failed: %s (grid %d)\n", hipGetErrorString(e), grid);
#else
    for (int p = 0; p < NPHASE; ++p) { a.ph_lo = p; a.ph_hi = p + 1; hipLaunchKernelGGL(hybrid_fwd, dim3(grid), dim3(NTHR), LDS_BYTES, stream, a); }
#endif
}
```

Baseline: 1.516 ms.

## Quantize FFN gate/up GEMMs to int8 with per-row and per-column scales

Replaces the bf16 gate/up projections of both SwiGLU FFNs with int8 MFMA GEMMs. Activations get a fused norm-plus-quantize pass with a per-row absmax scale, and weights are quantized per output column using an atomic absmax reduction. The goal is to double MFMA throughput and halve operand bytes for the largest GEMMs, at the cost of an extra phase and lower numerical precision that may break tolerance. Several loop unroll depths in norm, conv and scan code are also reduced.

```diff
diff --git a/kernel.hip b/kernel.hip
--- a/kernel.hip
+++ b/kernel.hip
@@ -32,7 +32,10 @@
 };
 
 __device__ __forceinline__ unsigned cvt_pk_bf16(float lo, float hi) { unsigned r; asm volatile("v_cvt_pk_bf16_f32 %0, %1, %2" : "=v"(r) : "v"(lo), "v"(hi)); return r; }
-template <class Epi, class Sched, bool ALIGN_EPI = false, bool SP2 = false>
+typedef int i32x4 __attribute__((ext_vector_type(4)));
+template <bool I8> struct AccSel { typedef f32x4 type; };
+template <> struct AccSel<true> { typedef i32x4 type; };
+template <class Epi, class Sched, bool ALIGN_EPI = false, bool SP2 = false, bool I8 = false>
 __device__ __forceinline__ void gemm_phase(PG8_LAS unsigned char* lds, const Gemm g, const Sched& S, const Epi& E) {
     const int tid = threadIdx.x, wid = __builtin_amdgcn_readfirstlane(tid >> 6), lane = tid & 63, wr = wid >> 2, wc = wid & 3, fr = lane & 15, fq = lane >> 4;
     const int K = g.K, nt = K / BK;
@@ -52,14 +55,16 @@
 #define PG8_LDA(dst, b, h) do { _Pragma("unroll") for (int m = 0; m < 4; ++m) _Pragma("unroll") for (int k = 0; k < 2; ++k) dst[m][k] = *(const PG8_LAS bf16x8*)(lds + PG8_SA(b, h) + aoff + m * 2048 + k * 1024); } while (0)
 #define PG8_LDB(dst, b, h) do { _Pragma("unroll") for (int n = 0; n < 2; ++n) _Pragma("unroll") for (int k = 0; k < 2; ++k) dst[n][k] = *(const PG8_LAS bf16x8*)(lds + PG8_SB(b, h) + boff + n * 2048 + k * 1024); } while (0)
 #define PG8_MMA(ai, bj, At, Bt) do { __builtin_amdgcn_s_setprio(1); _Pragma("unroll") for (int m = 0; m < 4; ++m) _Pragma("unroll") for (int n = 0; n < 2; ++n) _Pragma("unroll") for (int k = 0; k < 2; ++k) \
-        acc[ai][bj][m][n] = __builtin_amdgcn_mfma_f32_16x16x32_bf16(Bt[n][k], At[m][k], acc[ai][bj][m][n], 0, 0, 0); __builtin_amdgcn_s_setprio(0); } while (0)
+        { if constexpr (I8) acc[ai][bj][m][n] = __builtin_amdgcn_mfma_i32_16x16x64_i8(__builtin_bit_cast(i32x4, Bt[n][k]), __builtin_bit_cast(i32x4, At[m][k]), acc[ai][bj][m][n], 0, 0, 0); \
+          else acc[ai][bj][m][n] = __builtin_amdgcn_mfma_f32_16x16x32_bf16(Bt[n][k], At[m][k], acc[ai][bj][m][n], 0, 0, 0); } __builtin_amdgcn_s_setprio(0); } while (0)
 #define PG8_WAIT_V(n) asm volatile("s_waitcnt vmcnt(" #n ")" ::: "memory")
 #define PG8_WAIT_L(n) asm volatile("s_waitcnt lgkmcnt(" #n ")" ::: "memory")
 #define PG8_BAR __builtin_amdgcn_s_barrier()
 #define PG8_SCHED __builtin_amdgcn_sched_barrier(0)
     Unit cur, nxt; int ui = 0;
     if (!S.next(0, cur)) return;
-    f32x4 acc[2][2][4][2];
+    typedef typename AccSel<I8>::type AccT;
+    AccT acc[2][2][4][2];
 #pragma unroll
     for (int a = 0; a < 2; ++a)
 #pragma unroll
@@ -67,7 +72,7 @@
 #pragma unroll
             for (int m = 0; m < 4; ++m)
 #pragma unroll
-                for (int n = 0; n < 2; ++n) acc[a][b][m][n] = (f32x4){0.f, 0.f, 0.f, 0.f};
+                for (int n = 0; n < 2; ++n) acc[a][b][m][n] = (AccT){0, 0, 0, 0};
     bf16x8 At[4][2], B0[2][2], B1[2][2];
     const char* cA = (const char*)g.A + (size_t)cur.pm * tstep; const char* cB = (const char*)g.Bt + (size_t)cur.pn * tstep + (size_t)(cur.pm / g.pmb) * g.bstep;
     S.a_ready(cur);
@@ -131,7 +136,7 @@
 #pragma unroll
                 for (int m = 0; m < 4; ++m)
 #pragma unroll
-                    for (int n = 0; n < 2; ++n) acc[a][b][m][n] = (f32x4){0.f, 0.f, 0.f, 0.f};
+                    for (int n = 0; n < 2; ++n) acc[a][b][m][n] = (AccT){0, 0, 0, 0};
         cur = nxt; cA = nA; cB = nB; ++ui;
         if constexpr (ALIGN_EPI) { if (wr == 1) PG8_BAR; }
     }
@@ -167,6 +172,25 @@
             for (int m = 0; m < 4; ++m) { bf16_t* rowp = O + (size_t)(row0 + ai * HALF + m * 16) * ldc + col0;
                 f32x4 g0 = acc[ai][0][m][0], g1 = acc[ai][0][m][1], u0 = acc[ai][1][m][0], u1 = acc[ai][1][m][1];
                 if (FUSED) { const float rs = rsqrtf(rssq[row0 + ai * HALF + m * 16] * (1.f / 1024.f) + 1e-6f); g0 = g0 * rs + sg[0]; g1 = g1 * rs + sg[1]; u0 = u0 * rs + su[0]; u1 = u1 * rs + su[1]; }
+                u32x4 w; w.x = pk2(silu_f(g0[0]) * u0[0], silu_f(g0[1]) * u0[1]); w.y = pk2(silu_f(g0[2]) * u0[2], silu_f(g0[3]) * u0[3]);
+                w.z = pk2(silu_f(g1[0]) * u1[0], silu_f(g1[1]) * u1[1]); w.w = pk2(silu_f(g1[2]) * u1[2], silu_f(g1[3]) * u1[3]);
+                *(u32x4*)rowp = w; }
+    }
+};
+struct EpiSwiGLUq {
+    static constexpr bool PERM = true, AFTER_DRAIN = false;
+    bf16_t* O; const float* rowscale; const float* colscale; int ldc;
+    __device__ __forceinline__ void operator()(const i32x4 (&acc)[2][2][4][2], const Unit& u, int wr, int wc, int fr, int fq) const {
+        const int row0 = u.pm * BM + wr * 64 + fr, col0 = u.pn * HALF + wc * 32 + 8 * fq;
+        const float* sp = colscale + u.pn * BM + wc * 32 + 8 * fq;
+        const f32x4 sg0 = *(const f32x4*)sp, sg1 = *(const f32x4*)(sp + 4), su0 = *(const f32x4*)(sp + HALF), su1 = *(const f32x4*)(sp + HALF + 4);
+#pragma unroll
+        for (int ai = 0; ai < 2; ++ai)
+#pragma unroll
+            for (int m = 0; m < 4; ++m) { bf16_t* rowp = O + (size_t)(row0 + ai * HALF + m * 16) * ldc + col0;
+                const float rs = rowscale[row0 + ai * HALF + m * 16];
+                const f32x4 g0 = __builtin_convertvector(acc[ai][0][m][0], f32x4) * (sg0 * rs), g1 = __builtin_convertvector(acc[ai][0][m][1], f32x4) * (sg1 * rs);
+                const f32x4 u0 = __builtin_convertvector(acc[ai][1][m][0], f32x4) * (su0 * rs), u1 = __builtin_convertvector(acc[ai][1][m][1], f32x4) * (su1 * rs);
                 u32x4 w; w.x = pk2(silu_f(g0[0]) * u0[0], silu_f(g0[1]) * u0[1]); w.y = pk2(silu_f(g0[2]) * u0[2], silu_f(g0[3]) * u0[3]);
                 w.z = pk2(silu_f(g1[0]) * u1[0], silu_f(g1[1]) * u1[1]); w.w = pk2(silu_f(g1[2]) * u1[2], silu_f(g1[3]) * u1[3]);
                 *(u32x4*)rowp = w; }
@@ -290,6 +314,7 @@
 constexpr size_t MiB = 1u << 20;
 constexpr size_t WS_CTL = 0, CTL_ZERO_BYTES = 1 * MiB;
 constexpr size_t CTL_MOD = 65536, CTL_BAR = 16384, CTL_SSQ = 262144, CTL_RSSQ1 = 393216, CTL_RSSQ2 = 524288, CTL_SW2 = 655360, CTL_SW3 = 720896;
+constexpr size_t CTL_ROWSC = 720896, CTL_CMAX = 860160, CTL_COLSC = 917504;
 constexpr size_t WS_WGU1 = 2 * MiB, WS_WD1 = 13 * MiB, WS_WIN = 19 * MiB, WS_WOUT = 24 * MiB, WS_WGU2 = 26 * MiB, WS_WD2 = 37 * MiB;
 constexpr size_t WS_DT = 43 * MiB, WS_CD = 45 * MiB;
 constexpr size_t WS_U = 48 * MiB;
@@ -356,20 +381,28 @@
         if (n0 + n < N) *(v4u*)(WT + (size_t)map_row<MAP>(n0 + n) * K + k0 + 8 * c) = o; }
     LDS_WAIT(); asm volatile("" ::: "memory");
 }
-struct P0Args { const float *wg1, *wu1, *wd1, *wout, *wd2, *c, *wada, *bada; bf16 *WGU1, *WD1, *WOUT, *WD2; float* mod; };
+struct P0Args { const float *wg1, *wu1, *wd1, *wout, *wd2, *c, *wada, *bada, *wg2, *wu2; bf16 *WGU1, *WD1, *WOUT, *WD2; float* mod; unsigned* cmax; };
 __device__ __forceinline__ void p0_prologue(const Frame& F, const P0Args& A) {
     LAS float* scr = (LAS float*)(F.lds + F.wave * 16384);
     const int gw = F.vcu * NWAVES + F.wave, NGW = F.G * NWAVES;
-    constexpr int I_GU = (D / 64) * (DFF / 32), I_D = (DFF / 64) * (D / 32), I_O = (D / 64) * (D / 32);
-    constexpr int NITEMS = 2 * I_GU + 2 * I_D + I_O;
+    constexpr int I_D = (DFF / 64) * (D / 32), I_O = (D / 64) * (D / 32);
+    constexpr int NITEMS = 2 * I_D + I_O;
     for (int it = gw; it < NITEMS; it += NGW) {
         int r = it;
-        if (r < I_GU) { transpose_item<1>(A.wg1, D, DFF, A.WGU1, scr, r, F.lane); continue; } r -= I_GU;
-        if (r < I_GU) { transpose_item<2>(A.wu1, D, DFF, A.WGU1, scr, r, F.lane); continue; } r -= I_GU;
         if (r < I_D)  { transpose_item<0>(A.wd1, DFF, D, A.WD1, scr, r, F.lane); continue; } r -= I_D;
         if (r < I_D)  { transpose_item<0>(A.wd2, DFF, D, A.WD2, scr, r, F.lane); continue; } r -= I_D;
         transpose_item<0>(A.wout, D, D, A.WOUT, scr, r, F.lane);
     }
+    { constexpr int NCGW = DFF / 64, NKSW = D / 64;
+      for (int it = gw; it < 4 * NCGW * NKSW; it += NGW) {
+          const int mat = it / (NCGW * NKSW), rr = it % (NCGW * NKSW), cgp = rr % NCGW, ks = rr / NCGW, n = cgp * 64 + F.lane;
+          const float* W = mat == 0 ? A.wg1 : mat == 1 ? A.wu1 : mat == 2 ? A.wg2 : A.wu2;
+          const float* wp = W + (size_t)(ks * 64) * DFF + n;
+          float mx = 0.f;
+#pragma unroll 32
+          for (int kk = 0; kk < 64; ++kk) mx = fmaxf(mx, fabsf(wp[(size_t)kk * DFF]));
+          const int prow = (mat & 1) ? map_row<2>(n) : map_row<1>(n);
+          atomicMax(A.cmax + (mat >> 1) * NGU + prow, __float_as_uint(mx)); } }
     constexpr int NCG = NMOD / 64, NKS = D / 64;
     for (int it = gw; it < NCG * NKS; it += NGW) {
         const int cgp = it % NCG, ks = it / NCG, n = cgp * 64 + F.lane, k0 = ks * 64;
@@ -385,6 +418,26 @@
 #pragma unroll
         for (int b = 0; b < 4; ++b) __hip_atomic_fetch_add(A.mod + b * NMOD + n, acc[b] + bias, __ATOMIC_RELAXED, __HIP_MEMORY_SCOPE_AGENT);
     }
+}
+
+template <int MAP>
+__device__ __forceinline__ void quant_item(const float* W, int K, int N, signed char* WQ, const unsigned* cmax, float* colscale, LAS float* scr, int item, int lane) {
+    const int nblk = (N + 31) / 32, kb = item / nblk, nb = item % nblk, k0 = 64 * kb, n0 = 32 * nb;
+    const int nn = n0 + (lane & 31);
+#pragma unroll
+    for (int i = 0; i < 32; ++i) { const int kk = 2 * i + (lane >> 5); scr[kk * 33 + (lane & 31)] = nn < N ? W[(size_t)(k0 + kk) * N + nn] : 0.f; }
+    LDS_WAIT(); asm volatile("" ::: "memory");
+    const int c = lane & 7;
+#pragma unroll
+    for (int j = 0; j < 4; ++j) { const int n = (lane >> 3) + 8 * j; const LAS float* s = scr + (8 * c) * 33 + n;
+        const int prow = map_row<MAP>(n0 + n);
+        const float cm = fmaxf(__uint_as_float(cmax[prow]), 1e-30f), inv = 127.0f / cm;
+        unsigned lo = 0u, hi = 0u;
+#pragma unroll
+        for (int jj = 0; jj < 4; ++jj) { lo |= ((unsigned)((int)rintf(s[jj * 33] * inv)) & 0xffu) << (8 * jj); hi |= ((unsigned)((int)rintf(s[(jj + 4) * 33] * inv)) & 0xffu) << (8 * jj); }
+        v2u o; o.x = lo; o.y = hi;
+        if (n0 + n < N) { *(v2u*)(WQ + (size_t)prow * K + k0 + 8 * c) = o; if (kb == 0 && c == 0) colscale[prow] = cm * (1.0f / 127.0f); } }
+    LDS_WAIT(); asm volatile("" ::: "memory");
 }
 
 template <int MAP>
@@ -419,19 +472,58 @@
     }
     LDS_WAIT(); asm volatile("" ::: "memory");
 }
-struct PrepArgs { const float *win, *wg2, *wu2, *gain2, *gain3, *mod; bf16 *WINB, *WGU2B; float *sW2, *sW3; };
+struct PrepArgs { const float *win, *wg1, *wu1, *wg2, *wu2, *gain2, *mod; bf16* WINB; float* sW2; signed char *WGU1Q, *WGU2Q; const unsigned* cmax; float* colscale; };
 __device__ __forceinline__ void prep_phase(const Frame& F, const PrepArgs& A) {
     LAS float* scr = (LAS float*)(F.lds + F.wave * 16384);
     const int gw = F.vcu * NWAVES + F.wave, NGW = F.G * NWAVES;
     constexpr int I_GU = (D / 64) * (DFF / 32), I_IN = (D / 64) * ((IN_WIDTH + 31) / 32);
-    for (int it = gw; it < 2 * I_GU + I_IN; it += NGW) {
+    for (int it = gw; it < 4 * I_GU + I_IN; it += NGW) {
         int r = it;
         if (r < I_IN) { scale_item<3>(A.win, D, IN_WIDTH, A.WINB, (size_t)NPROJ_PAD * D, A.gain2, A.mod, 3, 4, A.sW2, NPROJ_PAD, scr, r, F.lane); continue; } r -= I_IN;
-        if (r < I_GU) { scale_item<1>(A.wg2, D, DFF, A.WGU2B, (size_t)NGU * D, A.gain3, A.mod, 6, 7, A.sW3, NGU, scr, r, F.lane); continue; } r -= I_GU;
-        scale_item<2>(A.wu2, D, DFF, A.WGU2B, (size_t)NGU * D, A.gain3, A.mod, 6, 7, A.sW3, NGU, scr, r, F.lane);
+        if (r < I_GU) { quant_item<1>(A.wg1, D, DFF, A.WGU1Q, A.cmax, A.colscale, scr, r, F.lane); continue; } r -= I_GU;
+        if (r < I_GU) { quant_item<2>(A.wu1, D, DFF, A.WGU1Q, A.cmax, A.colscale, scr, r, F.lane); continue; } r -= I_GU;
+        if (r < I_GU) { quant_item<1>(A.wg2, D, DFF, A.WGU2Q, A.cmax + NGU, A.colscale + NGU, scr, r, F.lane); continue; } r -= I_GU;
+        quant_item<2>(A.wu2, D, DFF, A.WGU2Q, A.cmax + NGU, A.colscale + NGU, scr, r, F.lane);
     }
     { const int gt = (F.vcu * NTHR + F.tid), NT = F.G * NTHR; v4u z = {0u, 0u, 0u, 0u}; constexpr int PER = (NPROJ_PAD - IN_WIDTH) * D / 8;
       for (int i = gt; i < 4 * PER; i += NT) { const int b = i / PER, j = i % PER; *(v4u*)(A.WINB + (size_t)b * NPROJ_PAD * D + (size_t)IN_WIDTH * D + (size_t)j * 8) = z; } }
+}
+
+template <bool IN_BF16>
+__device__ __forceinline__ void norm_q_phase(const Frame& F, const void* xin_, const float* gain, const float* mod, int i_shift, int i_scale, signed char* Uq, float* rowscale) {
+    const int gw = F.vcu * NWAVES + F.wave, NGW = F.G * NWAVES;
+    for (int m0 = gw * 16; m0 < M; m0 += NGW * 16) {
+        const int b = m0 / SEQ;
+        f32x4 gs[4], sh[4];
+#pragma unroll
+        for (int j = 0; j < 4; ++j) { const int col = 4 * F.lane + 256 * j;
+            const f32x4 g = *(const f32x4*)(gain + col), sc = *(const f32x4*)(mod + b * NMOD + i_scale * D + col);
+            gs[j] = g * (sc + 1.0f); sh[j] = *(const f32x4*)(mod + b * NMOD + i_shift * D + col); }
+        for (int r = 0; r < 16; ++r) {
+            f32x4 v[4]; float s = 0.f;
+            if (IN_BF16) { const v2u* xr = (const v2u*)((const bf16*)xin_ + (size_t)(m0 + r) * D) + F.lane;
+#pragma unroll
+                for (int j = 0; j < 4; ++j) { const v2u w = xr[64 * j]; v[j] = (f32x4){bf_lo(w.x), bf_hi(w.x), bf_lo(w.y), bf_hi(w.y)}; } }
+            else { const f32x4* xr = (const f32x4*)((const float*)xin_ + (size_t)(m0 + r) * D) + F.lane;
+#pragma unroll
+                for (int j = 0; j < 4; ++j) v[j] = xr[64 * j]; }
+#pragma unroll
+            for (int j = 0; j < 4; ++j) s += (v[j].x * v[j].x + v[j].y * v[j].y) + (v[j].z * v[j].z + v[j].w * v[j].w);
+            const float rstd = rsqrtf(wave_sum(s) * (1.f / D) + EPS);
+            float mx = 0.f;
+#pragma unroll
+            for (int j = 0; j < 4; ++j) { v[j] = v[j] * rstd * gs[j] + sh[j]; mx = fmaxf(mx, fmaxf(fmaxf(fabsf(v[j].x), fabsf(v[j].y)), fmaxf(fabsf(v[j].z), fabsf(v[j].w)))); }
+#pragma unroll
+            for (int o = 1; o < 64; o <<= 1) mx = fmaxf(mx, __shfl_xor(mx, o));
+            mx = fmaxf(mx, 1e-30f);
+            const float inv = 127.0f / mx;
+            unsigned* o4 = (unsigned*)(Uq + (size_t)(m0 + r) * D) + F.lane;
+#pragma unroll
+            for (int j = 0; j < 4; ++j) { const unsigned w = ((unsigned)((int)rintf(v[j].x * inv)) & 0xffu) | (((unsigned)((int)rintf(v[j].y * inv)) & 0xffu) << 8) | (((unsigned)((int)rintf(v[j].z * inv)) & 0xffu) << 16) | (((unsigned)((int)rintf(v[j].w * inv)) & 0xffu) << 24);
+                o4[64 * j] = w; }
+            if (F.lane == 0) rowscale[m0 + r] = mx * (1.0f / 127.0f);
+        }
+    }
 }
 
 template <bool IN_BF16>
@@ -444,31 +536,20 @@
         for (int j = 0; j < 4; ++j) { const int col = 4 * F.lane + 256 * j;
             const f32x4 g = *(const f32x4*)(gain + col), sc = *(const f32x4*)(mod + b * NMOD + i_scale * D + col);
             gs[j] = g * (sc + 1.0f); sh[j] = *(const f32x4*)(mod + b * NMOD + i_shift * D + col); }
-        for (int r4 = 0; r4 < 16; r4 += 4) {
-            f32x4 v[4][4]; float s[4];
-#pragma unroll
-            for (int q = 0; q < 4; ++q) {
-                if (IN_BF16) { const v2u* xr = (const v2u*)((const bf16*)xin_ + (size_t)(m0 + r4 + q) * D) + F.lane;
-#pragma unroll
-                    for (int j = 0; j < 4; ++j) { const v2u w = xr[64 * j]; v[q][j] = (f32x4){bf_lo(w.x), bf_hi(w.x), bf_lo(w.y), bf_hi(w.y)}; } }
-                else { const f32x4* xr = (const f32x4*)((const float*)xin_ + (size_t)(m0 + r4 + q) * D) + F.lane;
-#pragma unroll
-                    for (int j = 0; j < 4; ++j) v[q][j] = xr[64 * j]; } }
-#pragma unroll
-            for (int q = 0; q < 4; ++q) { s[q] = 0.f;
-#pragma unroll
-                for (int j = 0; j < 4; ++j) s[q] += (v[q][j].x * v[q][j].x + v[q][j].y * v[q][j].y) + (v[q][j].z * v[q][j].z + v[q][j].w * v[q][j].w); }
-#pragma unroll
-            for (int o = 1; o < 64; o <<= 1) {
-#pragma unroll
-                for (int q = 0; q < 4; ++q) s[q] += __shfl_xor(s[q], o); }
-#pragma unroll
-            for (int q = 0; q < 4; ++q) {
-                const float rstd = rsqrtf(s[q] * (1.f / D) + EPS);
-                v2u* o8 = (v2u*)(U + (size_t)(m0 + r4 + q) * D) + F.lane;
-#pragma unroll
-                for (int j = 0; j < 4; ++j) { const f32x4 o = v[q][j] * rstd * gs[j] + sh[j]; v2u w; w.x = pk2(o.x, o.y); w.y = pk2(o.z, o.w); o8[64 * j] = w; }
-            }
+        for (int r = 0; r < 16; ++r) {
+            f32x4 v[4]; float s = 0.f;
+            if (IN_BF16) { const v2u* xr = (const v2u*)((const bf16*)xin_ + (size_t)(m0 + r) * D) + F.lane;
+#pragma unroll
+                for (int j = 0; j < 4; ++j) { const v2u w = xr[64 * j]; v[j] = (f32x4){bf_lo(w.x), bf_hi(w.x), bf_lo(w.y), bf_hi(w.y)}; } }
+            else { const f32x4* xr = (const f32x4*)((const float*)xin_ + (size_t)(m0 + r) * D) + F.lane;
+#pragma unroll
+                for (int j = 0; j < 4; ++j) v[j] = xr[64 * j]; }
+#pragma unroll
+            for (int j = 0; j < 4; ++j) s += (v[j].x * v[j].x + v[j].y * v[j].y) + (v[j].z * v[j].z + v[j].w * v[j].w);
+            const float rstd = rsqrtf(wave_sum(s) * (1.f / D) + EPS);
+            v2u* o8 = (v2u*)(U + (size_t)(m0 + r) * D) + F.lane;
+#pragma unroll
+            for (int j = 0; j < 4; ++j) { const f32x4 o = v[j] * rstd * gs[j] + sh[j]; v2u w; w.x = pk2(o.x, o.y); w.y = pk2(o.z, o.w); o8[64 * j] = w; }
         }
     }
 }
@@ -572,13 +653,13 @@
             }
         }
 #pragma unroll 1
-        for (int it4 = 0; it4 < 2; ++it4) {
-            v4u raw[10];
-#pragma unroll
-            for (int u = 0; u < 10; ++u) { const int sidx = F.tid + NTHR * (10 * it4 + u), tok = sidx / 80, slot = sidx % 80; raw[u] = *(const v4u*)(A.P + (rowb + c * CH + tok) * NPROJ + PQ + slot * 8); }
-#pragma unroll
-            for (int u = 0; u < 10; ++u) {
-                const int sidx = F.tid + NTHR * (10 * it4 + u), tok = sidx / 80, slot = sidx % 80, head = slot >> 3, part = slot & 7;
+        for (int it4 = 0; it4 < 5; ++it4) {
+            v4u raw[4];
+#pragma unroll
+            for (int u = 0; u < 4; ++u) { const int sidx = F.tid + NTHR * (4 * it4 + u), tok = sidx / 80, slot = sidx % 80; raw[u] = *(const v4u*)(A.P + (rowb + c * CH + tok) * NPROJ + PQ + slot * 8); }
+#pragma unroll
+            for (int u = 0; u < 4; ++u) {
+                const int sidx = F.tid + NTHR * (4 * it4 + u), tok = sidx / 80, slot = sidx % 80, head = slot >> 3, part = slot & 7;
                 const int t = c * CH + tok;
                 bf16* p = A.P + (rowb + t) * NPROJ + PQ + slot * 8;
                 float v[8]; cvt8(raw[u], v);
@@ -703,13 +784,13 @@
     for (int e = gt; e < BATCH * 2 * 8 * 64 * 32; e += NT) {
         const int n4 = e & 31, p = (e >> 5) & 63, h = (e >> 11) & 7, dir = (e >> 14) & 1, b = e >> 15;
         float st[4] = {0.f, 0.f, 0.f, 0.f};
-        for (int c8 = 0; c8 < NCHUNK; c8 += 32) {
-            v2u v[32]; float cd[32];
-#pragma unroll
-            for (int j = 0; j < 32; ++j) { const int c = dir == 0 ? (c8 + j) : (NCHUNK - 1 - c8 - j); const int bc = b * NCHUNK + c;
+        for (int c8 = 0; c8 < NCHUNK; c8 += 16) {
+            v2u v[16]; float cd[16];
+#pragma unroll
+            for (int j = 0; j < 16; ++j) { const int c = dir == 0 ? (c8 + j) : (NCHUNK - 1 - c8 - j); const int bc = b * NCHUNK + c;
                 v[j] = *(const v2u*)(A.ST + ((size_t)((bc * 2 + dir) * 8 + h)) * 8192 + p * 128 + 4 * n4); cd[j] = A.CD[(bc * 2 + dir) * 8 + h]; }
 #pragma unroll
-            for (int j = 0; j < 32; ++j) { const int c = dir == 0 ? (c8 + j) : (NCHUNK - 1 - c8 - j); const int bc = b * NCHUNK + c;
+            for (int j = 0; j < 16; ++j) { const int c = dir == 0 ? (c8 + j) : (NCHUNK - 1 - c8 - j); const int bc = b * NCHUNK + c;
                 v2u o; o.x = pk2(st[0], st[1]); o.y = pk2(st[2], st[3]);
                 *(v2u*)(A.ST + ((size_t)((bc * 2 + dir) * 8 + h)) * 8192 + p * 128 + 4 * n4) = o;
                 st[0] = st[0] * cd[j] + bf_lo(v[j].x); st[1] = st[1] * cd[j] + bf_hi(v[j].x); st[2] = st[2] * cd[j] + bf_lo(v[j].y); st[3] = st[3] * cd[j] + bf_hi(v[j].y); }
@@ -913,7 +994,7 @@
 #ifndef MK_ONE_LAUNCH
 #define MK_ONE_LAUNCH 1
 #endif
-constexpr int NPHASE = 11;
+constexpr int NPHASE = 12;
 struct Args { const float* in[25]; float* out; unsigned char* ws; int ph_lo, ph_hi; };
 __global__ void __launch_bounds__(NTHR, 2) hybrid_fwd(Args args) {
     extern __shared__ __attribute__((aligned(16))) unsigned char lds_raw[];
@@ -929,7 +1010,8 @@
     float* out = args.out;
     float* mod = (float*)(ws + WS_CTL + CTL_MOD);
     bf16 *WGU1 = (bf16*)(ws + WS_WGU1), *WD1 = (bf16*)(ws + WS_WD1), *WINB = (bf16*)(ws + WS_WINB), *WOUT = (bf16*)(ws + WS_WOUT), *WGU2B = (bf16*)(ws + WS_WGU2B), *WD2 = (bf16*)(ws + WS_WD2);
-    float* DT = (float*)(ws + WS_DT); float* CD = (float*)(ws + WS_CD); float* ssq = (float*)(ws + WS_CTL + CTL_SSQ); float* rssq1 = (float*)(ws + WS_CTL + CTL_RSSQ1); float* rssq2 = (float*)(ws + WS_CTL + CTL_RSSQ2); float* sW2 = (float*)(ws + WS_CTL + CTL_SW2); float* sW3 = (float*)(ws + WS_CTL + CTL_SW3);
+    float* DT = (float*)(ws + WS_DT); float* CD = (float*)(ws + WS_CD); float* ssq = (float*)(ws + WS_CTL + CTL_SSQ); float* rssq1 = (float*)(ws + WS_CTL + CTL_RSSQ1); float* rssq2 = (float*)(ws + WS_CTL + CTL_RSSQ2); float* sW2 = (float*)(ws + WS_CTL + CTL_SW2); float* rowsc = (float*)(ws + WS_CTL + CTL_ROWSC); unsigned* cmax = (unsigned*)(ws + WS_CTL + CTL_CMAX); float* colsc = (float*)(ws + WS_CTL + CTL_COLSC);
+    signed char* WGU1Q = (signed char*)(ws + WS_WGU1); signed char* WGU2Q = (signed char*)(ws + WS_WGU2); signed char* UQ = (signed char*)(ws + WS_U);
     bf16 *U = (bf16*)(ws + WS_U), *H = (bf16*)(ws + WS_H), *P = (bf16*)(ws + WS_H), *XBC = (bf16*)out, *ST = (bf16*)out + (size_t)M * 1024, *X1 = (bf16*)(ws + WS_X1);
     const int lo = args.ph_lo, hi = args.ph_hi;
     cg::grid_group grid = cg::this_grid();
@@ -955,10 +1037,10 @@
 #define DUP(k) (((DUPM >> (k)) & 1) != 0)
 #define PHASE(k, ...) if (IN(k)) { __VA_ARGS__; if (DUP(k)) { xcd_barrier(bar); __VA_ARGS__; } } SEAM(k);
     if (lo > hi) grid.sync();
-    PHASE(0, { P0Args A{ffn1_wg, ffn1_wu, ffn1_wd, w_out, ffn2_wd, cvec, w_ada, b_ada, WGU1, WD1, WOUT, WD2, mod}; p0_prologue(F, A); })
-    PHASE(1, { norm_phase<false>(F, x, norm_ffn1, mod, 0, 1, U); PrepArgs A{w_in, ffn2_wg, ffn2_wu, norm_mix, norm_ffn2, mod, WINB, WGU2B, sW2, sW3}; prep_phase(F, A); })
-    PHASE(2, { pg8::Gemm g{U, WGU1, M, NGU, D, 0, 1 << 30}; pg8::StaticOrder S; S.init(M, NGU, F.G, (int)blockIdx.x); pg8::EpiSwiGLU<false> E{H, nullptr, nullptr, DFF, 0, SEQ};
-        pg8::gemm_phase<pg8::EpiSwiGLU<false>, pg8::StaticOrder, true, true>(F.lds, g, S, E); })
+    PHASE(0, { P0Args A{ffn1_wg, ffn1_wu, ffn1_wd, w_out, ffn2_wd, cvec, w_ada, b_ada, ffn2_wg, ffn2_wu, WGU1, WD1, WOUT, WD2, mod, cmax}; p0_prologue(F, A); })
+    PHASE(1, { norm_q_phase<false>(F, x, norm_ffn1, mod, 0, 1, UQ, rowsc); PrepArgs A{w_in, ffn1_wg, ffn1_wu, ffn2_wg, ffn2_wu, norm_mix, mod, WINB, sW2, WGU1Q, WGU2Q, cmax, colsc}; prep_phase(F, A); })
+    PHASE(2, { pg8::Gemm g{(const bf16*)UQ, (const bf16*)WGU1Q, M, NGU, D / 2, 0, 1 << 30}; pg8::StaticOrder S; S.init(M, NGU, F.G, (int)blockIdx.x); pg8::EpiSwiGLUq E{H, rowsc, colsc, DFF};
+        pg8::gemm_phase<pg8::EpiSwiGLUq, pg8::StaticOrder, true, true, true>(F.lds, g, S, E); })
     PHASE(3, { pg8::Gemm g{H, WD1, M, D, DFF, 0, 1 << 30}; pg8::StaticOrder S; S.init(M, D, F.G, (int)blockIdx.x, WGM_N4); pg8::EpiResid<false, true, false, true> E{x, X1, mod + 2 * D, nullptr, rssq1, D, NMOD, SEQ, 0.5f, 0.f};
         pg8::gemm_phase<pg8::EpiResid<false, true, false, true>, pg8::StaticOrder, EPI_ALIGN, true>(F.lds, g, S, E); })
     PHASE(4, { pg8::Gemm g{X1, WINB, M, NPROJ_PAD, D, (size_t)NPROJ_PAD * D * 2, SEQ / 256}; pg8::StaticOrder S; S.init(M, NPROJ_PAD, F.G, (int)blockIdx.x); pg8::EpiProj E{P, DT, dt_bias, rssq1, sW2, NPROJ, NPROJ / 256, NPROJ_PAD, SEQ};
@@ -968,11 +1050,12 @@
     PHASE(6, { SsdArgs A{P, XBC, DT, a_log, d_skip, ssd_nw, ST, CD, U, ssq}; ssd_scan_phase(F, A); })
     PHASE(7, { SsdArgs A{P, XBC, DT, a_log, d_skip, ssd_nw, ST, CD, U, ssq}; ssd_out_phase(F, A); if (F.G != BATCH * NCHUNK) xcd_barrier(bar); else __syncthreads();
                AttnArgs B{P, U, sink, qnw, knw, ssq}; attn_phase(F, B); })
-    PHASE(8, { pg8::Gemm g{U, WOUT, M, D, D, 0, 1 << 30}; pg8::StaticOrder S; S.init(M, D, F.G, (int)blockIdx.x, WGM_N4); pg8::EpiResid<true, true, true, true> E{X1, X1, mod + 5 * D, ssq, rssq2, D, NMOD, SEQ, 1.0f, 1.f / 512.f};
-        pg8::gemm_phase<pg8::EpiResid<true, true, true, true>, pg8::StaticOrder, EPI_ALIGN, true>(F.lds, g, S, E); })
-    PHASE(9, { pg8::Gemm g{X1, WGU2B, M, NGU, D, (size_t)NGU * D * 2, SEQ / 256}; pg8::StaticOrder S; S.init(M, NGU, F.G, (int)blockIdx.x); pg8::EpiSwiGLU<true> E{H, rssq2, sW3, DFF, NGU, SEQ};
-        pg8::gemm_phase<pg8::EpiSwiGLU<true>, pg8::StaticOrder, true, true>(F.lds, g, S, E); })
-    PHASE(10, { pg8::Gemm g{H, WD2, M, D, DFF, 0, 1 << 30}; pg8::StaticOrder S; S.init(M, D, F.G, (int)blockIdx.x, WGM_N4); pg8::EpiResid<true, false> E{X1, out, mod + 8 * D, nullptr, nullptr, D, NMOD, SEQ, 0.5f, 0.f};
+    PHASE(8, { pg8::Gemm g{U, WOUT, M, D, D, 0, 1 << 30}; pg8::StaticOrder S; S.init(M, D, F.G, (int)blockIdx.x, WGM_N4); pg8::EpiResid<true, true, true, false> E{X1, X1, mod + 5 * D, ssq, nullptr, D, NMOD, SEQ, 1.0f, 1.f / 512.f};
+        pg8::gemm_phase<pg8::EpiResid<true, true, true, false>, pg8::StaticOrder, EPI_ALIGN, true>(F.lds, g, S, E); })
+    PHASE(9, { norm_q_phase<true>(F, X1, norm_ffn2, mod, 6, 7, UQ, rowsc); })
+    PHASE(10, { pg8::Gemm g{(const bf16*)UQ, (const bf16*)WGU2Q, M, NGU, D / 2, 0, 1 << 30}; pg8::StaticOrder S; S.init(M, NGU, F.G, (int)blockIdx.x); pg8::EpiSwiGLUq E{H, rowsc, colsc + NGU, DFF};
+        pg8::gemm_phase<pg8::EpiSwiGLUq, pg8::StaticOrder, true, true, true>(F.lds, g, S, E); })
+    PHASE(11, { pg8::Gemm g{H, WD2, M, D, DFF, 0, 1 << 30}; pg8::StaticOrder S; S.init(M, D, F.G, (int)blockIdx.x, WGM_N4); pg8::EpiResid<true, false> E{X1, out, mod + 8 * D, nullptr, nullptr, D, NMOD, SEQ, 0.5f, 0.f};
         pg8::gemm_phase<pg8::EpiResid<true, false>, pg8::StaticOrder, EPI_ALIGN, true>(F.lds, g, S, E); })
 #undef IN
 #undef SEAM
```

New measurement: 1.340 ms. -11.6%, faster.
